# Kernel optimization log

Hardware: AMD Instinct MI355X
Metric: run time of the kernel (lower is better)

## Reference

```python
import math
import jax
import jax.numpy as jnp
from jax import lax

D_MODEL = 2048
BATCH = 2
SEQ = 4096
DEPTH = 4

GRID_W = 64
CTX_LEN = 256
N_MIXERS = 4
NORM_EPS = 1e-6
D_FF = 4 * D_MODEL
N_ADA = 6
FNO_GROUPS = 4
GMLP_CHUNK = 128
GMLP_HEADS = 16
GMLP_WIDTH = D_MODEL
DIFF_HEADS = 8
DIFF_HEAD_DIM = D_MODEL // DIFF_HEADS // 2
DIFF_BLOCK_Q = 128
ROPE_THETA = 10000.0
GLA_HEADS = 4
GLA_DK = D_MODEL // 2
GLA_DV = D_MODEL
GLA_DK_HEAD = GLA_DK // GLA_HEADS
GLA_DV_HEAD = GLA_DV // GLA_HEADS
GLA_GATE_RANK = 16
GLA_TAU = 16.0
GLA_CHUNK = 64
GLA_IN = 2 * GLA_DK + 2 * GLA_DV + 2 * GLA_GATE_RANK


def _layer_count(kind):
    return len(range(kind, DEPTH, N_MIXERS))


def _rmsnorm(x, g, eps=NORM_EPS):
    xf = x.astype(jnp.float32)
    y = xf * lax.rsqrt(jnp.mean(xf * xf, axis=-1, keepdims=True) + eps)
    return (y * g.astype(jnp.float32)).astype(x.dtype)


def _layernorm(x, g, b, eps=1e-5):
    xf = x.astype(jnp.float32)
    mu = jnp.mean(xf, axis=-1, keepdims=True)
    xc = xf - mu
    var = jnp.mean(xc * xc, axis=-1, keepdims=True)
    return (xc * lax.rsqrt(var + eps) * g.astype(jnp.float32) + b.astype(jnp.float32)).astype(x.dtype)


def _modulate(x, g, shift, scale):
    return _rmsnorm(x, g) * (1 + scale) + shift


def _sq_relu_mlp(h, w_in, w_out):
    return jnp.square(jax.nn.relu(h @ w_in)) @ w_out


def fourier_mix(h, w_out):
    b, n, d = h.shape
    hg = h.astype(jnp.float32).reshape(b, n, FNO_GROUPS, d // FNO_GROUPS)
    f = jnp.fft.fftn(hg, axes=(1, 3), norm='ortho').real
    return f.reshape(b, n, d).astype(h.dtype) @ w_out


def chunk_gmlp(h, w_in, ln_g, ln_b, w_s, b_s, w_out):
    b, n, _ = h.shape
    z = jax.nn.gelu(h @ w_in, approximate=False)
    u, v = jnp.split(z, 2, axis=-1)
    v = _layernorm(v, ln_g, ln_b)
    vc = v.reshape(b, n // GMLP_CHUNK, GMLP_CHUNK, GMLP_HEADS, GMLP_WIDTH // GMLP_HEADS)
    s = jnp.einsum('hpq,bcqhe->bcphe', w_s, vc) + b_s.T[:, :, None]
    return (u * s.reshape(b, n, GMLP_WIDTH)) @ w_out


def _axial_rope(n, head_dim):
    rows = n // GRID_W
    row = jnp.broadcast_to(jnp.arange(rows)[:, None], (rows, GRID_W)).reshape(-1).astype(jnp.float32)
    col = jnp.broadcast_to(jnp.arange(GRID_W)[None, :], (rows, GRID_W)).reshape(-1).astype(jnp.float32)
    n_freq = head_dim // 4
    inv = ROPE_THETA ** (-jnp.arange(n_freq, dtype=jnp.float32) / n_freq)
    ang = jnp.concatenate([row[:, None] * inv, col[:, None] * inv], axis=-1)
    return jnp.cos(ang), jnp.sin(ang)


def _apply_rope(x, cos, sin):
    x1, x2 = jnp.split(x, 2, axis=-1)
    cos = cos.astype(x.dtype)
    sin = sin.astype(x.dtype)
    return jnp.concatenate([x1 * cos - x2 * sin, x1 * sin + x2 * cos], axis=-1)


def diff_attention(hx, hc, w_in, lam_vecs, subln_g, w_out, lam_init):
    b, n, d = hx.shape
    nh, hd = DIFF_HEADS, DIFF_HEAD_DIM

    def qkv(h):
        l = h.shape[1]
        q, k, v = jnp.split(h @ w_in, 3, axis=-1)
        q = q.reshape(b, l, nh, 2, hd).transpose(0, 2, 3, 1, 4)
        k = k.reshape(b, l, nh, 2, hd).transpose(0, 2, 3, 1, 4)
        v = v.reshape(b, l, nh, 2 * hd).transpose(0, 2, 1, 3)
        return q, k, v

    qx, kx, vx = qkv(hx)
    qc, kc, vc = qkv(hc)
    cos, sin = _axial_rope(n, hd)
    qx = _apply_rope(qx, cos, sin)
    kx = _apply_rope(kx, cos, sin)
    lam = (jnp.exp(jnp.sum(lam_vecs[0].astype(jnp.float32) * lam_vecs[1].astype(jnp.float32)))
           - jnp.exp(jnp.sum(lam_vecs[2].astype(jnp.float32) * lam_vecs[3].astype(jnp.float32)))
           + lam_init)
    scale = hd ** -0.5

    def attend(q, k, v):
        s = jnp.einsum('bhcqd,bhckd->bhcqk', q, k, preferred_element_type=jnp.float32) * scale
        p = jax.nn.softmax(s, axis=-1)
        a = p[:, :, 0] - lam * p[:, :, 1]
        return jnp.einsum('bhqk,bhkv->bhqv', a.astype(v.dtype), v)

    oc = attend(qc, kc, vc)
    k_all = jnp.concatenate([kx, kc], axis=3)
    v_all = jnp.concatenate([vx, vc], axis=2)
    nb = n // DIFF_BLOCK_Q
    q_blocks = jnp.moveaxis(qx.reshape(b, nh, 2, nb, DIFF_BLOCK_Q, hd), 3, 0)
    ox = lax.map(lambda qb: attend(qb, k_all, v_all), q_blocks)
    ox = jnp.moveaxis(ox, 0, 2).reshape(b, nh, n, 2 * hd)

    def finish(o):
        o = _rmsnorm(o, subln_g) * (1 - lam_init)
        return o.transpose(0, 2, 1, 3).reshape(b, o.shape[2], d) @ w_out

    return finish(ox), finish(oc)


def _gla_scan(q, k, v, g, s0):
    b, nh, l, _ = q.shape
    nc = l // GLA_CHUNK
    mask = jnp.tril(jnp.ones((GLA_CHUNK, GLA_CHUNK), dtype=bool))

    def to_chunks(t):
        return jnp.moveaxis(t.reshape(b, nh, nc, GLA_CHUNK, t.shape[-1]), 2, 0)

    def step(s, inp):
        qc, kc, vc, gc = inp
        bcum = jnp.cumsum(gc, axis=-2)
        blast = bcum[..., -1:, :]
        q_dec = qc * jnp.exp(bcum)
        k_inv = kc * jnp.exp(-bcum)
        k_tail = kc * jnp.exp(blast - bcum)
        att = jnp.where(mask, jnp.einsum('bhtd,bhsd->bhts', q_dec, k_inv), 0.0)
        o = jnp.einsum('bhtd,bhdv->bhtv', q_dec, s) + jnp.einsum('bhts,bhsv->bhtv', att, vc)
        s_new = jnp.exp(blast)[..., 0, :, None] * s + jnp.einsum('bhsd,bhsv->bhdv', k_tail, vc)
        return s_new, o

    s_final, o = lax.scan(step, s0, (to_chunks(q), to_chunks(k), to_chunks(v), to_chunks(g)))
    return jnp.moveaxis(o, 0, 2).reshape(b, nh, l, v.shape[-1]), s_final


def _gla_final_state(k, v, g):
    bcum = jnp.cumsum(g, axis=2)
    return jnp.einsum('bhsd,bhsv->bhdv', k * jnp.exp(bcum[:, :, -1:] - bcum), v)


def gla_mix(hx, hc, w_in, w_gate_up, b_gate, norm_g, w_out, need_ctx_out):
    b = hx.shape[0]
    splits = [GLA_DK, 2 * GLA_DK, 2 * GLA_DK + GLA_DV, 2 * GLA_DK + 2 * GLA_DV,
              2 * GLA_DK + 2 * GLA_DV + GLA_GATE_RANK]

    def project(h):
        l = h.shape[1]

        def heads(t, e):
            return t.reshape(b, l, GLA_HEADS, e).transpose(0, 2, 1, 3).astype(jnp.float32)

        q, k, v, r, gd_f, gd_b = jnp.split(h @ w_in, splits, axis=-1)

        def log_gate(gd, j):
            z = (gd @ w_gate_up[j] + b_gate[j]).astype(jnp.float32)
            return heads(jax.nn.log_sigmoid(z) / GLA_TAU, GLA_DK_HEAD)

        q = heads(q, GLA_DK_HEAD) * (GLA_DK_HEAD ** -0.5)
        return q, heads(k, GLA_DK_HEAD), heads(v, GLA_DV_HEAD), r, log_gate(gd_f, 0), log_gate(gd_b, 1)

    def flip(t):
        return jnp.flip(t, axis=2)

    def finish(o, r):
        o = _rmsnorm(o.astype(r.dtype), norm_g)
        l = o.shape[2]
        o = o.transpose(0, 2, 1, 3).reshape(b, l, GLA_DV)
        return (o * jax.nn.silu(r)) @ w_out

    qx, kx, vx, rx, gfx, gbx = project(hx)
    qc, kc, vc, rc, gfc, gbc = project(hc)
    zeros = jnp.zeros((b, GLA_HEADS, GLA_DK_HEAD, GLA_DV_HEAD), jnp.float32)
    if need_ctx_out:
        oc_f, sc_f = _gla_scan(qc, kc, vc, gfc, zeros)
        oc_b, sc_b = _gla_scan(flip(qc), flip(kc), flip(vc), flip(gbc), zeros)
        oc = finish(oc_f + flip(oc_b), rc)
    else:
        sc_f = _gla_final_state(kc, vc, gfc)
        sc_b = _gla_final_state(flip(kc), flip(vc), flip(gbc))
        oc = None
    ox_f, _ = _gla_scan(qx, kx, vx, gfx, sc_f)
    ox_b, _ = _gla_scan(flip(qx), flip(kx), flip(vx), flip(gbx), sc_b)
    return finish(ox_f + flip(ox_b), rx), oc


def setup_inputs(seed: int = 0) -> dict:
    key = jax.random.key(seed)
    keys = iter(jax.random.split(key, 32))
    f32 = jnp.float32
    d = D_MODEL

    def nrm(shape, scale):
        return jax.random.normal(next(keys), shape, f32) * scale

    def gain(shape):
        return 1.0 + 0.05 * jax.random.normal(next(keys), shape, f32)

    n_a, n_b, n_c, n_d = (_layer_count(m) for m in range(N_MIXERS))
    return {
        'x': nrm((BATCH, SEQ, d), 1.0),
        'c': nrm((BATCH, d), 1.0),
        'ctx': nrm((BATCH, CTX_LEN, d), 1.0),
        'c_ctx': nrm((d,), 1.0),
        'w_ada': nrm((DEPTH, d, N_ADA * d), 0.5 * d ** -0.5),
        'b_ada': nrm((DEPTH, N_ADA * d), 0.02),
        'g_norm_mix': gain((DEPTH, d)),
        'g_norm_ffn': gain((DEPTH, d)),
        'w_ffn_in': nrm((DEPTH, d, D_FF), d ** -0.5),
        'w_ffn_out': nrm((DEPTH, D_FF, d), D_FF ** -0.5),
        'g_final': gain((d,)),
        'fno_w_out': nrm((n_a, d, d), d ** -0.5),
        'gmlp_w_in': nrm((n_b, d, 2 * GMLP_WIDTH), d ** -0.5),
        'gmlp_ln_g': gain((n_b, GMLP_WIDTH)),
        'gmlp_ln_b': nrm((n_b, GMLP_WIDTH), 0.02),
        'gmlp_w_s': nrm((n_b, GMLP_HEADS, GMLP_CHUNK, GMLP_CHUNK), GMLP_CHUNK ** -0.5),
        'gmlp_b_s': gain((n_b, GMLP_HEADS, GMLP_CHUNK)),
        'gmlp_w_out': nrm((n_b, GMLP_WIDTH, d), GMLP_WIDTH ** -0.5),
        'diff_w_in': nrm((n_c, d, 3 * d), d ** -0.5),
        'diff_lambda': nrm((n_c, 4, DIFF_HEAD_DIM), 0.1),
        'diff_subln_g': gain((n_c, 2 * DIFF_HEAD_DIM)),
        'diff_w_out': nrm((n_c, d, d), d ** -0.5),
        'gla_w_in': nrm((n_d, d, GLA_IN), d ** -0.5),
        'gla_w_gate_up': nrm((n_d, 2, GLA_GATE_RANK, GLA_DK), GLA_GATE_RANK ** -0.5),
        'gla_b_gate': nrm((n_d, 2, GLA_DK), 0.1),
        'gla_norm_g': gain((n_d, GLA_DV_HEAD)),
        'gla_w_out': nrm((n_d, GLA_DV, d), GLA_DV ** -0.5),
    }


def reference(x, c, ctx, c_ctx, w_ada, b_ada, g_norm_mix, g_norm_ffn, w_ffn_in, w_ffn_out, g_final,
              fno_w_out, gmlp_w_in, gmlp_ln_g, gmlp_ln_b, gmlp_w_s, gmlp_b_s, gmlp_w_out,
              diff_w_in, diff_lambda, diff_subln_g, diff_w_out,
              gla_w_in, gla_w_gate_up, gla_b_gate, gla_norm_g, gla_w_out):
    silu_c = jax.nn.silu(c)
    silu_cc = jax.nn.silu(c_ctx)
    for i in range(DEPTH):
        kind, j = i % N_MIXERS, i // N_MIXERS
        last = i == DEPTH - 1
        mod_x = (silu_c @ w_ada[i] + b_ada[i])[:, None, :]
        mod_c = silu_cc @ w_ada[i] + b_ada[i]
        sh1, sc1, ga1, sh2, sc2, ga2 = jnp.split(mod_x, N_ADA, axis=-1)
        ch1, cs1, cg1, ch2, cs2, cg2 = jnp.split(mod_c, N_ADA, axis=-1)
        hx = _modulate(x, g_norm_mix[i], sh1, sc1)
        hc = _modulate(ctx, g_norm_mix[i], ch1, cs1)
        if kind == 0:
            ox, oc = fourier_mix(hx, fno_w_out[j]), fourier_mix(hc, fno_w_out[j])
        elif kind == 1:
            gp = (gmlp_w_in[j], gmlp_ln_g[j], gmlp_ln_b[j], gmlp_w_s[j], gmlp_b_s[j], gmlp_w_out[j])
            ox, oc = chunk_gmlp(hx, *gp), chunk_gmlp(hc, *gp)
        elif kind == 2:
            lam_init = 0.8 - 0.6 * math.exp(-0.3 * i)
            ox, oc = diff_attention(hx, hc, diff_w_in[j], diff_lambda[j], diff_subln_g[j],
                                    diff_w_out[j], lam_init)
        else:
            ox, oc = gla_mix(hx, hc, gla_w_in[j], gla_w_gate_up[j], gla_b_gate[j], gla_norm_g[j],
                             gla_w_out[j], not last)
        x = x + ga1 * ox
        x = x + ga2 * _sq_relu_mlp(_modulate(x, g_norm_ffn[i], sh2, sc2), w_ffn_in[i], w_ffn_out[i])
        if not last:
            ctx = ctx + cg1 * oc
            ctx = ctx + cg2 * _sq_relu_mlp(_modulate(ctx, g_norm_ffn[i], ch2, cs2), w_ffn_in[i], w_ffn_out[i])
    return _rmsnorm(x, g_final)
```

## Files before the change

### kernel.hip

```cpp
#include <hip/hip_runtime.h>
#include <math.h>
#include <stdio.h>
#include <stdint.h>
constexpr int D = 2048, BATCH = 2, SEQ = 4096, CTX = 256, RB = SEQ + CTX, M = BATCH * RB, DFF = 8192;
constexpr int NMOD = 6 * D;
constexpr int LDH = DFF + 64;
#define LAS __attribute__((address_space(3)))
#define GAS __attribute__((address_space(1)))
typedef unsigned short bf16_t;
typedef short bf16x8 __attribute__((ext_vector_type(8)));
typedef float f32x4 __attribute__((ext_vector_type(4)));
typedef float f32x2 __attribute__((ext_vector_type(2)));
typedef float f32x16 __attribute__((ext_vector_type(16)));
typedef unsigned u32x4 __attribute__((ext_vector_type(4)));
typedef unsigned u32x2 __attribute__((ext_vector_type(2)));
typedef short s16x4 __attribute__((ext_vector_type(4)));

__device__ __forceinline__ unsigned cvt_pk_bf16(float lo, float hi) { unsigned r; asm volatile("v_cvt_pk_bf16_f32 %0, %1, %2" : "=v"(r) : "v"(lo), "v"(hi)); return r; }
__device__ __forceinline__ float bf2f(unsigned short h) { return __uint_as_float((unsigned)h << 16); }
__device__ __forceinline__ float bflo(unsigned w) { return __uint_as_float(w << 16); }
__device__ __forceinline__ float bfhi(unsigned w) { return __uint_as_float(w & 0xffff0000u); }
#define LDS_WAIT() asm volatile("s_waitcnt lgkmcnt(0)" ::: "memory")
#define VM_WAIT() asm volatile("s_waitcnt vmcnt(0)" ::: "memory")

__device__ __forceinline__ int mrow_of_tile(int pm) { const int b = pm >= 17 ? 1 : 0; const int t = pm - 17 * b; return t == 16 ? 2 : b; }

namespace pg8 {
constexpr int BM = 256, BK = 64, HALF = 128, HTB = HALF * BK * 2, STAGE_BYTES = 8 * HTB, NXCD = 8, WGM = 8;
__host__ __device__ __forceinline__ int lds_byte(int r, int c) { const int st = (r >> 4) * 2 + (c >> 5), rr = r & 15, cc = c & 31, ob = rr * 64 + cc * 2; return st * 1024 + (ob ^ (((ob >> 9) & 1) << 5)); }
__host__ __device__ __forceinline__ void stage_rc(int b, int& R, int& C) { const int st = b / 1024, sb = b % 1024, swz = sb ^ (((sb >> 9) & 1) << 5); R = (st >> 1) * 16 + swz / 64; C = (st & 1) * 32 + (swz % 64) / 2; }
__host__ __device__ __forceinline__ int perm32(int rho) { const int n = rho >> 4, i = rho & 15; return 8 * (i >> 2) + 4 * n + (i & 3); }

struct Unit { int pm, pn, z; size_t aoff, boff; };
struct Gemm { const bf16_t* A; const bf16_t* Bt; int lda, ldb, K; };

__device__ __forceinline__ bool static_tile(int i, int G, int c, int nM, int nN, int& pm, int& pn) {
    const int nwg = nM * nN; const long L = (long)i * G + c; if (L >= nwg) return false;
    int wgid = (int)L; { const int q = nwg / NXCD, r = nwg % NXCD, xcd = wgid % NXCD, off = wgid / NXCD; wgid = (xcd < r ? xcd * (q + 1) : r * (q + 1) + (xcd - r) * q) + off; }
    const int nig = WGM * nN, gid = wgid / nig, fm = gid * WGM, gsz = (nM - fm) < WGM ? (nM - fm) : WGM;
    pm = fm + ((wgid % nig) % gsz); pn = (wgid % nig) / gsz; return true;
}
struct Sched2D {
    int nM, nN, G, c, lda, ldb, skip_ctx, rep = 1;
    __device__ __forceinline__ bool next(int i, Unit& u) const {
        int pm, pn; if (!static_tile(rep == 2 ? (i >> 1) : i, G, c, nM, nN, pm, pn)) return false;
        if (skip_ctx) pm += (pm >= 16) ? 1 : 0;
        u.pm = pm; u.pn = pn; u.z = 0; u.aoff = (size_t)pm * BM * lda * 2; u.boff = (size_t)pn * BM * ldb * 2; return true;
    }
};

template <class Epi, class Sched, bool ALIGN_EPI>
__device__ __forceinline__ void gemm_phase(LAS unsigned char* lds, const Gemm g, const Sched& S, const Epi& E) {
    const int tid = threadIdx.x, wid = __builtin_amdgcn_readfirstlane(tid >> 6), lane = tid & 63, wr = wid >> 2, wc = wid & 3, fr = lane & 15, fq = lane >> 4;
    const int nt = g.K / BK;
    unsigned voffA[2], voffB[2];
#pragma unroll
    for (int i = 0; i < 2; ++i) { int R, C; stage_rc(tid * 16 + i * 8192, R, C); const int Rb = Epi::PERM ? ((R & ~31) + perm32(R & 31)) : R;
        voffA[i] = (unsigned)(R * g.lda + C) * 2u; voffB[i] = (unsigned)(Rb * g.ldb + C) * 2u; }
    const size_t kstep = (size_t)(BK * 2);
    const size_t hstepA = (size_t)HALF * g.lda * 2, hstepB = (size_t)HALF * g.ldb * 2;
    const unsigned ldsw = (unsigned)wid * 1024u;
    const int aoff = lds_byte(wr * 64 + fr, fq * 8), boff = lds_byte(wc * 32 + fr, fq * 8);
#define PG8_SA(b, h) (((b) * 2 + (h)) * HTB)
#define PG8_SB(b, h) ((4 + (b) * 2 + (h)) * HTB)
#define PG8_STAGE(bufoff, gbase, voff) do { _Pragma("unroll") for (int _i = 0; _i < 2; ++_i) \
        __builtin_amdgcn_global_load_lds((const unsigned*)((const char*)(gbase) + (voff)[_i]), (LAS unsigned*)(lds + (bufoff) + ldsw + _i * 8192), 16, 0, 0); } while (0)
#define PG8_LDA(dst, b, h) do { _Pragma("unroll") for (int m = 0; m < 4; ++m) _Pragma("unroll") for (int k = 0; k < 2; ++k) dst[m][k] = *(const LAS bf16x8*)(lds + PG8_SA(b, h) + aoff + m * 2048 + k * 1024); } while (0)
#define PG8_LDB(dst, b, h) do { _Pragma("unroll") for (int n = 0; n < 2; ++n) _Pragma("unroll") for (int k = 0; k < 2; ++k) dst[n][k] = *(const LAS bf16x8*)(lds + PG8_SB(b, h) + boff + n * 2048 + k * 1024); } while (0)
#define PG8_MMA(ai, bj, At, Bt) do { __builtin_amdgcn_s_setprio(1); _Pragma("unroll") for (int m = 0; m < 4; ++m) _Pragma("unroll") for (int n = 0; n < 2; ++n) _Pragma("unroll") for (int k = 0; k < 2; ++k) \
        acc[ai][bj][m][n] = __builtin_amdgcn_mfma_f32_16x16x32_bf16(Bt[n][k], At[m][k], acc[ai][bj][m][n], 0, 0, 0); __builtin_amdgcn_s_setprio(0); } while (0)
#define PG8_WAIT_V(n) asm volatile("s_waitcnt vmcnt(" #n ")" ::: "memory")
#define PG8_WAIT_L(n) asm volatile("s_waitcnt lgkmcnt(" #n ")" ::: "memory")
#define PG8_BAR __builtin_amdgcn_s_barrier()
#define PG8_SCHED __builtin_amdgcn_sched_barrier(0)
    Unit cur, nxt; int ui = 0;
    if (!S.next(0, cur)) return;
    f32x4 acc[2][2][4][2];
#pragma unroll
    for (int a = 0; a < 2; ++a)
#pragma unroll
        for (int b = 0; b < 2; ++b)
#pragma unroll
            for (int m = 0; m < 4; ++m)
#pragma unroll
                for (int n = 0; n < 2; ++n) acc[a][b][m][n] = (f32x4){0.f, 0.f, 0.f, 0.f};
    bf16x8 At[4][2], B0[2][2], B1[2][2];
    const char* cA = (const char*)g.A + cur.aoff; const char* cB = (const char*)g.Bt + cur.boff;
    PG8_STAGE(PG8_SB(0, 0), cB, voffB); PG8_STAGE(PG8_SB(0, 1), cB + hstepB, voffB); PG8_STAGE(PG8_SA(0, 0), cA, voffA); PG8_STAGE(PG8_SA(0, 1), cA + hstepA, voffA);
    if (wr == 1) PG8_BAR;
    PG8_WAIT_V(2); PG8_BAR;
    PG8_STAGE(PG8_SB(1, 0), cB + kstep, voffB); PG8_STAGE(PG8_SA(1, 0), cA + kstep, voffA); PG8_STAGE(PG8_SB(1, 1), cB + hstepB + kstep, voffB);
    PG8_WAIT_V(6); PG8_BAR;
    for (;;) {
        const bool has_next = S.next(ui + 1, nxt);
        const char* nA = has_next ? (const char*)g.A + nxt.aoff : cA; const char* nB = has_next ? (const char*)g.Bt + nxt.boff : cB;
        for (int t = 0; t < nt; t += 2) {
            const bool last = (t == nt - 2);
            const char* a1 = cA + (size_t)(t + 1) * kstep;
            const char* a2 = last ? nA : cA + (size_t)(t + 2) * kstep; const char* b2 = last ? nB : cB + (size_t)(t + 2) * kstep;
            const char* a3 = a2 + kstep; const char* b3 = b2 + kstep;
            PG8_LDB(B0, 0, 0); PG8_LDB(B1, 0, 1); PG8_SCHED; PG8_LDA(At, 0, 0); PG8_STAGE(PG8_SA(1, 1), a1 + hstepA, voffA);
            PG8_WAIT_V(8); PG8_WAIT_L(0); PG8_BAR; PG8_MMA(0, 0, At, B0); PG8_MMA(0, 1, At, B1); PG8_BAR; PG8_SCHED;
            PG8_LDA(At, 0, 1); PG8_STAGE(PG8_SB(0, 0), b2, voffB); PG8_STAGE(PG8_SB(0, 1), b2 + hstepB, voffB); PG8_STAGE(PG8_SA(0, 0), a2, voffA);
            PG8_WAIT_V(8); PG8_WAIT_L(0); PG8_BAR; PG8_MMA(1, 0, At, B0); PG8_MMA(1, 1, At, B1); PG8_BAR; PG8_SCHED;
            PG8_LDB(B0, 1, 0); PG8_LDB(B1, 1, 1); PG8_SCHED; PG8_LDA(At, 1, 0); PG8_STAGE(PG8_SA(0, 1), a2 + hstepA, voffA);
            PG8_WAIT_V(8); PG8_WAIT_L(0); PG8_BAR; PG8_MMA(0, 0, At, B0); PG8_MMA(0, 1, At, B1); PG8_BAR; PG8_SCHED;
            PG8_LDA(At, 1, 1); PG8_STAGE(PG8_SB(1, 0), b3, voffB); PG8_STAGE(PG8_SB(1, 1), b3 + hstepB, voffB); PG8_STAGE(PG8_SA(1, 0), a3, voffA);
            PG8_WAIT_V(8); PG8_WAIT_L(0); PG8_BAR; PG8_MMA(1, 0, At, B0); PG8_MMA(1, 1, At, B1); PG8_BAR; PG8_SCHED;
        }
        if constexpr (ALIGN_EPI) { if (wr == 0) PG8_BAR; }
        E(acc, cur, wr, wc, fr, fq);
        if (!has_next) break;
#pragma unroll
        for (int a = 0; a < 2; ++a)
#pragma unroll
            for (int b = 0; b < 2; ++b)
#pragma unroll
                for (int m = 0; m < 4; ++m)
#pragma unroll
                    for (int n = 0; n < 2; ++n) acc[a][b][m][n] = (f32x4){0.f, 0.f, 0.f, 0.f};
        cur = nxt; cA = nA; cB = nB; ++ui;
        if constexpr (ALIGN_EPI) { if (wr == 1) PG8_BAR; }
    }
    PG8_WAIT_V(0);
    if constexpr (!ALIGN_EPI) { if (wr == 0) PG8_BAR; }
    PG8_BAR;
#undef PG8_SA
#undef PG8_SB
#undef PG8_STAGE
#undef PG8_LDA
#undef PG8_LDB
#undef PG8_MMA
#undef PG8_WAIT_V
#undef PG8_WAIT_L
#undef PG8_BAR
#undef PG8_SCHED
}

__device__ __forceinline__ f32x2 gelu_pk(f32x2 v) {
    const f32x2 av = __builtin_elementwise_abs(v), d = av * 0.2316418882f + 1.0f;
    f32x2 t; t.x = __builtin_amdgcn_rcpf(d.x); t.y = __builtin_amdgcn_rcpf(d.y);
    f32x2 q = t * 0.5307027145f + (-0.7265760135f); q = q * t + 0.7107068705f; q = q * t + (-0.142248368f); q = q * t + 0.127414796f; q = q * t;
    const f32x2 s = (v * v) * (-0.72134752044f);
    f32x2 e; e.x = __builtin_amdgcn_exp2f(s.x); e.y = __builtin_amdgcn_exp2f(s.y);
    const f32x2 m = v * (q * e), r = v - m;
    f32x2 o; o.x = v.x < 0.f ? m.x : r.x; o.y = v.y < 0.f ? m.y : r.y; return o;
}
template <int ACT> struct EpiBf16 {
    static constexpr bool PERM = true;
    bf16_t* O; int ldc; float scale;
    __device__ __forceinline__ void operator()(const f32x4 (&acc)[2][2][4][2], const Unit& u, int wr, int wc, int fr, int fq) const {
        const int row0 = u.pm * BM + wr * 64 + fr, col0 = u.pn * BM + wc * 32 + 8 * fq;
#pragma unroll
        for (int ai = 0; ai < 2; ++ai)
#pragma unroll
            for (int m = 0; m < 4; ++m) { bf16_t* rowp = O + (size_t)(row0 + ai * HALF + m * 16) * ldc + col0;
#pragma unroll
                for (int bj = 0; bj < 2; ++bj) { f32x4 v0 = acc[ai][bj][m][0], v1 = acc[ai][bj][m][1];
                    if (ACT == 2) { v0 = __builtin_elementwise_max(v0, (f32x4){0.f, 0.f, 0.f, 0.f}); v1 = __builtin_elementwise_max(v1, (f32x4){0.f, 0.f, 0.f, 0.f}); v0 = v0 * v0; v1 = v1 * v1; }
                    else { v0 = v0 * scale; v1 = v1 * scale; }
                    u32x4 w; w.x = cvt_pk_bf16(v0[0], v0[1]); w.y = cvt_pk_bf16(v0[2], v0[3]); w.z = cvt_pk_bf16(v1[0], v1[1]); w.w = cvt_pk_bf16(v1[2], v1[3]);
                    *(u32x4*)(rowp + bj * HALF) = w; } }
    }
};
struct EpiResid {
    static constexpr bool PERM = false;
    float* X; const float* gate;
    __device__ __forceinline__ void operator()(const f32x4 (&acc)[2][2][4][2], const Unit& u, int wr, int wc, int fr, int fq) const {
        const int row0 = u.pm * BM + wr * 64 + fr, col0 = u.pn * BM + wc * 32 + 4 * fq;
        const float* gp = gate + (size_t)mrow_of_tile(u.pm) * NMOD + col0;
        f32x4 gv[2][2];
#pragma unroll
        for (int bj = 0; bj < 2; ++bj)
#pragma unroll
            for (int n = 0; n < 2; ++n) gv[bj][n] = *(const f32x4*)(gp + bj * HALF + n * 16);
#pragma unroll
        for (int ai = 0; ai < 2; ++ai)
#pragma unroll
            for (int m = 0; m < 4; ++m) { float* rowp = X + (size_t)(row0 + ai * HALF + m * 16) * D + col0;
#pragma unroll
                for (int bj = 0; bj < 2; ++bj)
#pragma unroll
                    for (int n = 0; n < 2; ++n) { f32x4* p = (f32x4*)(rowp + bj * HALF + n * 16); *p = *p + gv[bj][n] * acc[ai][bj][m][n]; } }
    }
};

template <bool STATS> struct EpiGeluStats {
    static constexpr bool PERM = true;
    bf16_t* O; int ldc; float* stats;
    __device__ __forceinline__ void operator()(const f32x4 (&acc)[2][2][4][2], const Unit& u, int wr, int wc, int fr, int fq) const {
        const int row0 = u.pm * BM + wr * 64 + fr, col0 = u.pn * BM + wc * 32 + 8 * fq;
        const bool st = STATS && (u.pn >= 8);
#pragma unroll
        for (int ai = 0; ai < 2; ++ai)
#pragma unroll
            for (int m = 0; m < 4; ++m) { const int row = row0 + ai * HALF + m * 16; bf16_t* rowp = O + (size_t)row * ldc + col0; float s = 0.f, q = 0.f;
#pragma unroll
                for (int bj = 0; bj < 2; ++bj) { f32x4 v0 = acc[ai][bj][m][0], v1 = acc[ai][bj][m][1];
                    f32x2 a = gelu_pk((f32x2){v0[0], v0[1]}), b = gelu_pk((f32x2){v0[2], v0[3]}), c = gelu_pk((f32x2){v1[0], v1[1]}), d = gelu_pk((f32x2){v1[2], v1[3]});
                    s += (a.x + a.y) + (b.x + b.y) + (c.x + c.y) + (d.x + d.y);
                    q += (a.x * a.x + a.y * a.y) + (b.x * b.x + b.y * b.y) + (c.x * c.x + c.y * c.y) + (d.x * d.x + d.y * d.y);
                    u32x4 w; w.x = cvt_pk_bf16(a.x, a.y); w.y = cvt_pk_bf16(b.x, b.y); w.z = cvt_pk_bf16(c.x, c.y); w.w = cvt_pk_bf16(d.x, d.y);
                    *(u32x4*)(rowp + bj * HALF) = w; }
                if (st) { s += __shfl_xor(s, 16); s += __shfl_xor(s, 32); q += __shfl_xor(q, 16); q += __shfl_xor(q, 32);
                    if (fq == 0) *(f32x2*)(stats + (((size_t)row * 8 + (u.pn - 8)) * 4 + wc) * 2) = (f32x2){s, q}; } }
    }
};
struct SchedChan {
    int G, c;
    __device__ __forceinline__ bool next(int i, Unit& u) const {
        const int L = i * G + c; if (L >= 544) return false;
        int b, g, pm, pn, ctx;
        if (L < 512) { ctx = 0; pn = L & 15; pm = (L >> 4) & 3; g = (L >> 6) & 3; b = L >> 8; }
        else { const int r = L - 512; ctx = 1; pn = 0; pm = r & 3; g = (r >> 2) & 3; b = r >> 4; }
        u.pm = pm; u.pn = pn; u.z = b | (g << 1) | (ctx << 3);
        u.aoff = (size_t)pm * BM * 512 * 2;
        u.boff = ((size_t)(b * RB + (ctx ? SEQ : pn * BM)) * D + g * 512) * 2;
        return true;
    }
};
struct EpiChan {
    static constexpr bool PERM = true;
    bf16_t* PB; bf16_t* PBc;
    __device__ __forceinline__ void operator()(const f32x4 (&acc)[2][2][4][2], const Unit& u, int wr, int wc, int fr, int fq) const {
        const int b = u.z & 1, g = (u.z >> 1) & 3, ctx = u.z >> 3;
        const int ldc = ctx ? 512 : LDH;
        bf16_t* base = (ctx ? PBc + (size_t)b * 2048 * 512 : PB + (size_t)b * 2048 * LDH) + (size_t)(g * 512 + (u.pm & 1) * 256) * ldc + (u.pm >> 1) * (ctx ? 256 : 4096) + u.pn * BM;
        const int row0 = wr * 64 + fr, col0 = wc * 32 + 8 * fq;
#pragma unroll
        for (int ai = 0; ai < 2; ++ai)
#pragma unroll
            for (int m = 0; m < 4; ++m) { bf16_t* rowp = base + (size_t)(row0 + ai * HALF + m * 16) * ldc + col0;
#pragma unroll
                for (int bj = 0; bj < 2; ++bj) { const f32x4 v0 = acc[ai][bj][m][0], v1 = acc[ai][bj][m][1];
                    u32x4 w; w.x = cvt_pk_bf16(v0[0], v0[1]); w.y = cvt_pk_bf16(v0[2], v0[3]); w.z = cvt_pk_bf16(v1[0], v1[1]); w.w = cvt_pk_bf16(v1[2], v1[3]);
                    *(u32x4*)(rowp + bj * HALF) = w; } }
    }
};
struct SchedPosL {
    int G, c, rep = 1;
    __device__ __forceinline__ bool next(int i, Unit& u) const {
        int pm, pn; if (!static_tile(rep == 2 ? (i >> 1) : i, G, c, 32, 8, pm, pn)) return false;
        const int b = pm >> 4; pm &= 15;
        u.pm = b * 17 + pm; u.pn = pn; u.z = b; u.aoff = (size_t)pm * BM * LDH * 2; u.boff = ((size_t)b * 2048 + pn * BM) * LDH * 2; return true;
    }
};
struct SchedPosC {
    int G, c;
    __device__ __forceinline__ bool next(int i, Unit& u) const {
        const int L = i * G + (G - 1 - c); if (L >= 16) return false;
        const int b = L >> 3, pn = L & 7;
        u.pm = b * 17 + 16; u.pn = pn; u.z = b; u.aoff = 0; u.boff = ((size_t)b * 2048 + pn * BM) * 512 * 2; return true;
    }
};

struct EpiQKV {
    static constexpr bool PERM = true;
    bf16_t* O; const float* rope;
    __device__ __forceinline__ void operator()(const f32x4 (&acc)[2][2][4][2], const Unit& u, int wr, int wc, int fr, int fq) const {
        const int rloc = wr * 64 + fr, col0 = u.pn * BM + wc * 32 + 8 * fq;
        const int mr = mrow_of_tile(u.pm); const bool dorope = (u.pn < 16) && (mr != 2);
        const int b = u.pm >= 17 ? 1 : 0, t0 = (u.pm - 17 * b) * BM; const int i0 = wc * 16 + 4 * fq;
        const float qs = (u.pn < 8) ? 0.12751743074602448f : 1.f;
#pragma unroll
        for (int ai = 0; ai < 2; ++ai)
#pragma unroll
            for (int m = 0; m < 4; ++m) { const int rl = rloc + ai * HALF + m * 16; bf16_t* rowp = O + (size_t)(u.pm * BM + rl) * 6144 + col0;
                f32x4 cs = {1.f, 1.f, 1.f, 1.f}, sn = {0.f, 0.f, 0.f, 0.f};
                if (dorope) { const int pos = t0 + rl; cs = *(const f32x4*)(rope + (size_t)pos * 64 + i0); sn = *(const f32x4*)(rope + (size_t)4096 * 64 + (size_t)pos * 64 + i0); }
                cs = cs * qs; sn = sn * qs;
#pragma unroll
                for (int bj = 0; bj < 2; ++bj) { const f32x4 v0 = acc[ai][bj][m][0], v1 = acc[ai][bj][m][1];
                    const float e0 = v0[0] * cs[0] - v0[1] * sn[0], o0 = v0[0] * sn[0] + v0[1] * cs[0];
                    const float e1 = v0[2] * cs[1] - v0[3] * sn[1], o1 = v0[2] * sn[1] + v0[3] * cs[1];
                    const float e2 = v1[0] * cs[2] - v1[1] * sn[2], o2 = v1[0] * sn[2] + v1[1] * cs[2];
                    const float e3 = v1[2] * cs[3] - v1[3] * sn[3], o3 = v1[2] * sn[3] + v1[3] * cs[3];
                    u32x4 w; w.x = cvt_pk_bf16(e0, o0); w.y = cvt_pk_bf16(e1, o1); w.z = cvt_pk_bf16(e2, o2); w.w = cvt_pk_bf16(e3, o3);
                    *(u32x4*)(rowp + bj * HALF) = w; } }
    }
};

struct EpiGla {
    static constexpr bool PERM = true;
    bf16_t* O; float* GD;
    __device__ __forceinline__ void operator()(const f32x4 (&acc)[2][2][4][2], const Unit& u, int wr, int wc, int fr, int fq) const {
        const int row0 = u.pm * BM + wr * 64 + fr, col0 = u.pn * BM + wc * 32 + 8 * fq;
        const bool gd = (u.pn == 24) && (wc == 0);
#pragma unroll
        for (int ai = 0; ai < 2; ++ai)
#pragma unroll
            for (int m = 0; m < 4; ++m) { const int row = row0 + ai * HALF + m * 16; bf16_t* rowp = O + (size_t)row * 6400 + col0;
#pragma unroll
                for (int bj = 0; bj < 2; ++bj) { const f32x4 v0 = acc[ai][bj][m][0], v1 = acc[ai][bj][m][1];
                    u32x4 w; w.x = cvt_pk_bf16(v0[0], v0[1]); w.y = cvt_pk_bf16(v0[2], v0[3]); w.z = cvt_pk_bf16(v1[0], v1[1]); w.w = cvt_pk_bf16(v1[2], v1[3]);
                    *(u32x4*)(rowp + bj * HALF) = w;
                    if (bj == 0 && gd) { *(f32x4*)(GD + (size_t)row * 32 + 8 * fq) = v0; *(f32x4*)(GD + (size_t)row * 32 + 8 * fq + 4) = v1; } } }
    }
};

struct SchedCtxSplit {
    int nN, KS, G, c, lda, ldb, kpiece;
    __device__ __forceinline__ bool next(int i, Unit& u) const {
        const int L = i * G + c; if (L >= 2 * nN * KS) return false;
        const int ks = L / (2 * nN), rem = L % (2 * nN), bt = rem / nN, pn = rem % nN;
        u.pm = bt ? 33 : 16; u.pn = pn; u.z = ks | (bt << 8);
        u.aoff = ((size_t)u.pm * BM * lda + (size_t)ks * kpiece) * 2; u.boff = ((size_t)pn * BM * ldb + (size_t)ks * kpiece) * 2; return true;
    }
};
struct EpiPartial {
    static constexpr bool PERM = false;
    float* PB;
    __device__ __forceinline__ void operator()(const f32x4 (&acc)[2][2][4][2], const Unit& u, int wr, int wc, int fr, int fq) const {
        const int ks = u.z & 255, bt = u.z >> 8;
        float* base = PB + ((size_t)ks * 512 + bt * 256 + wr * 64 + fr) * D + u.pn * BM + wc * 32 + 4 * fq;
#pragma unroll
        for (int ai = 0; ai < 2; ++ai)
#pragma unroll
            for (int m = 0; m < 4; ++m) { float* rowp = base + (size_t)(ai * HALF + m * 16) * D;
#pragma unroll
                for (int bj = 0; bj < 2; ++bj)
#pragma unroll
                    for (int n = 0; n < 2; ++n) *(f32x4*)(rowp + bj * HALF + n * 16) = acc[ai][bj][m][n]; }
    }
};
}

#define XB_TMO      128
#define XB_XCNT(j)  (256  + 64 * (j))
#define XB_XSUB(j)  (1280 + 64 * (j))
#define XB_XGEN(j)  (2304 + 64 * (j))
#define XB_TOP      3328
#define XB_TOPGEN   3392
#define XCD_BAR_WORDS 3456
#define XB_SPIN_CAP (1u << 18)
__device__ __forceinline__ unsigned xb_ld(unsigned* p)              { return __hip_atomic_load(p, __ATOMIC_RELAXED, __HIP_MEMORY_SCOPE_AGENT); }
__device__ __forceinline__ unsigned xb_add(unsigned* p, unsigned v) { return __hip_atomic_fetch_add(p, v, __ATOMIC_RELAXED, __HIP_MEMORY_SCOPE_AGENT); }
__device__ __forceinline__ unsigned xb_xcc_id() { return (unsigned)__builtin_amdgcn_s_getreg((3 << 11) | 20) & 0xFu; }
#define XB_SPIN(cond, bar) do { unsigned _sp = 0; while (cond) { __builtin_amdgcn_s_sleep(1); \
    if ((++_sp & 255u) == 0u) { if (xb_ld(&(bar)[XB_TMO])) break; if (_sp > XB_SPIN_CAP) { atomicAdd(&(bar)[XB_TMO], 1u); break; } } } } while (0)
struct XcdBarrier { unsigned* bar; unsigned x; volatile LAS unsigned* st; };
__device__ __forceinline__ XcdBarrier xcd_barrier_post(unsigned* bar, volatile LAS unsigned* st) {
    XcdBarrier b; b.bar = bar; b.x = xb_xcc_id(); b.st = st;
    if (threadIdx.x == 0) (void)xb_add(&bar[XB_XCNT(b.x)], 1u);
    return b;
}
__device__ __forceinline__ void xcd_barrier_complete(unsigned* bar, unsigned x, unsigned& nloc, unsigned& nx) {
    const unsigned G = gridDim.x * gridDim.y * gridDim.z;
    unsigned sum, cnt, mine, sp = 0u;
    for (;;) {
        sum = 0u; cnt = 0u; mine = 0u;
#pragma unroll
        for (unsigned j = 0; j < 16; ++j) { const unsigned c = xb_ld(&bar[XB_XCNT(j)]); sum += c; cnt += (c > 0u) ? 1u : 0u; mine = (j == x) ? c : mine; }
        if (sum == G) break;
        __builtin_amdgcn_s_sleep(1);
        if ((++sp & 255u) == 0u) { if (xb_ld(&bar[XB_TMO])) break; if (sp > XB_SPIN_CAP) { atomicAdd(&bar[XB_TMO], 1u); break; } }
    }
    nloc = mine > 0u ? mine : 1u; nx = cnt > 0u ? cnt : 1u;
}
__device__ __forceinline__ void xcd_barrier(const XcdBarrier& b) {
    asm volatile("s_waitcnt vmcnt(0)" ::: "memory");
    __syncthreads();
    if (threadIdx.x == 0) {
        unsigned* bar = b.bar;
        __builtin_amdgcn_s_waitcnt(0);
        unsigned nloc = b.st[0], nx = b.st[1];
        if (nloc == 0u) { xcd_barrier_complete(bar, b.x, nloc, nx); b.st[0] = nloc; b.st[1] = nx; }
        const unsigned old = xb_add(&bar[XB_XSUB(b.x)], 1u);
        const unsigned gen = old / nloc;
        if (old + 1u == (gen + 1u) * nloc) {
            __builtin_amdgcn_fence(__ATOMIC_RELEASE, "agent");
            asm volatile("s_waitcnt vmcnt(0)" ::: "memory");
            const unsigned og = xb_add(&bar[XB_TOP], 1u);
            const unsigned tg = og / nx;
            if (og + 1u == (tg + 1u) * nx) xb_add(&bar[XB_TOPGEN], 1u);
            else XB_SPIN(xb_ld(&bar[XB_TOPGEN]) == tg, bar);
            __builtin_amdgcn_fence(__ATOMIC_ACQUIRE, "agent");
            xb_add(&bar[XB_XGEN(b.x)], 1u);
            asm volatile("s_waitcnt vmcnt(0)" ::: "memory");
        } else {
            XB_SPIN(xb_ld(&bar[XB_XGEN(b.x)]) == gen, bar);
            __builtin_amdgcn_fence(__ATOMIC_ACQUIRE, "agent");
            asm volatile("s_waitcnt vmcnt(0)" ::: "memory");
        }
    }
    __syncthreads();
}
constexpr size_t MiB = 1u << 20;
constexpr size_t WS_CTL = 0, CTL_ZERO_BYTES = 4 * MiB;
constexpr size_t WS_MOD = 1 * MiB;
constexpr size_t WS_WIN_T = 4 * MiB;
constexpr size_t WS_WOUT_T = WS_WIN_T + 128 * MiB;
constexpr size_t WS_FNO_T = WS_WOUT_T + 130 * MiB;
constexpr size_t WS_GMIN_T = WS_FNO_T + 8 * MiB;
constexpr size_t WS_GMOUT_T = WS_GMIN_T + 16 * MiB;
constexpr size_t WS_DFIN_T = WS_GMOUT_T + 8 * MiB;
constexpr size_t WS_DFOUT_T = WS_DFIN_T + 24 * MiB;
constexpr size_t WS_GLIN_T = WS_DFOUT_T + 8 * MiB;
constexpr size_t WS_GLOUT_T = WS_GLIN_T + 25 * MiB;
constexpr size_t WS_TC = WS_GLOUT_T + 8 * MiB;
constexpr size_t WS_PT = WS_TC + 1 * MiB;
constexpr size_t WS_PC = WS_PT + 65 * MiB;
constexpr size_t WS_ROPE = WS_PC + 1 * MiB;
constexpr size_t WS_GMWS = WS_ROPE + 2 * MiB;
constexpr size_t WS_XR = WS_GMWS + 1 * MiB;
constexpr size_t WS_H = WS_XR + 68 * MiB;
constexpr size_t WS_BIG = WS_H + 34 * MiB;
constexpr size_t WS_A2 = WS_BIG + 138 * MiB;
constexpr size_t WS_F1 = WS_A2 + 34 * MiB;
constexpr size_t WS_F2 = WS_F1 + 68 * MiB;
constexpr size_t WS_LNS = WS_F1;
constexpr size_t WS_G1 = WS_F2 + 68 * MiB;
constexpr size_t WS_NAIVE = WS_G1 + 128 * MiB;
constexpr size_t WS_END_MK = WS_NAIVE;

constexpr int NWAVES = 8;
constexpr int RING_BYTES = 131072, LDS_BYTES = 163840, MISC_OFF = LDS_BYTES - 1024;

struct Args { const float* in[27]; float* out; unsigned char* ws; int ph_lo, ph_hi, li, pad; };

struct Frame {
    LAS unsigned char* lds; volatile LAS unsigned* MISC; unsigned* ctl;
    int tid, lane, wave, vcu, G;
};
__device__ __forceinline__ float wave_sum(float v) {
#pragma unroll
    for (int o = 1; o < 64; o <<= 1) v += __shfl_xor(v, o);
    return v;
}
__device__ __forceinline__ unsigned f2bf(float f) { unsigned u = __float_as_uint(f); return (u + 0x7fffu + ((u >> 16) & 1u)) >> 16; }
__device__ __forceinline__ unsigned pk2(float lo, float hi) { return f2bf(lo) | (f2bf(hi) << 16); }

template <int MAP>
__device__ __forceinline__ void transpose_item(const float* W, int K, int N, bf16_t* WT, int ldt, LAS float* scr, int item, int lane) {
    const int nblk = N / 32, kb = item / nblk, nb = item % nblk, k0 = 64 * kb, n0 = 32 * nb;
#pragma unroll 8
    for (int i = 0; i < 32; ++i) { const int kk = 2 * i + (lane >> 5); scr[kk * 33 + (lane & 31)] = W[(size_t)(k0 + kk) * N + n0 + (lane & 31)]; }
    LDS_WAIT(); asm volatile("" ::: "memory");
    const int c = lane & 7;
#pragma unroll
    for (int j = 0; j < 4; ++j) { const int n = (lane >> 3) + 8 * j; const LAS float* s = scr + (8 * c) * 33 + n;
        u32x4 o; o.x = pk2(s[0 * 33], s[1 * 33]); o.y = pk2(s[2 * 33], s[3 * 33]); o.z = pk2(s[4 * 33], s[5 * 33]); o.w = pk2(s[6 * 33], s[7 * 33]);
        int nn = n0 + n;
        if (MAP == 1) { if (nn < 4096) { const int blk = nn >> 7, w = nn & 127, sgn = w >> 6, i2 = w & 63; nn = blk * 128 + 2 * i2 + sgn; } }
        *(u32x4*)(WT + (size_t)nn * ldt + k0 + 8 * c) = o; }
    LDS_WAIT(); asm volatile("" ::: "memory");
}
template <int MAP>
__device__ __forceinline__ void transpose_all(Frame& F, const float* W, int K, int N, bf16_t* WT, int ldt = 0) {
    if (ldt == 0) ldt = K;
    LAS float* scr = (LAS float*)(F.lds + F.wave * 16384);
    const int gw = F.vcu * NWAVES + F.wave, NGW = F.G * NWAVES, nitems = (K / 64) * (N / 32);
    for (int it = gw; it < nitems; it += NGW) transpose_item<MAP>(W, K, N, WT, ldt, scr, it, F.lane);
}

__device__ __forceinline__ void phase_prologue(Frame& F, const Args& a) {
    unsigned char* ws = a.ws;
    const int gw = F.vcu * NWAVES + F.wave, NGW = F.G * NWAVES, lane = F.lane;
    {
        float* XR = (float*)(ws + WS_XR);
        for (int row = gw; row < M; row += NGW) {
            const int b = row >= RB ? 1 : 0, t = row - b * RB;
            const float* src = t < SEQ ? a.in[0] + (size_t)(b * SEQ + t) * D : a.in[2] + (size_t)(b * CTX + (t - SEQ)) * D;
            const f32x4* s4 = (const f32x4*)src + lane; f32x4* d4 = (f32x4*)(XR + (size_t)row * D) + lane;
#pragma unroll
            for (int j = 0; j < 8; ++j) d4[64 * j] = s4[64 * j];
        }
    }
    if (F.vcu < 192) {
        float* MOD = (float*)(ws + WS_MOD);
        const float* c = a.in[1]; const float* cc = a.in[3]; const float* wa = a.in[4]; const float* ba = a.in[5];
        const int l = F.vcu / 48, jg = F.vcu % 48, col = jg * 256 + 4 * lane, w = F.wave;
        const float* wp = wa + ((size_t)l * D + w * 256) * NMOD + col;
        f32x4 a0 = {0.f, 0.f, 0.f, 0.f}, a1 = a0, a2 = a0;
#pragma unroll 8
        for (int k = 0; k < 256; ++k) {
            const f32x4 wv = *(const f32x4*)(wp + (size_t)k * NMOD);
            const int kk = w * 256 + k;
            float c0 = c[kk], c1 = c[D + kk], c2 = cc[kk];
            c0 = c0 / (1.f + __expf(-c0)); c1 = c1 / (1.f + __expf(-c1)); c2 = c2 / (1.f + __expf(-c2));
            a0 = a0 + wv * c0; a1 = a1 + wv * c1; a2 = a2 + wv * c2;
        }
        LAS float* part = (LAS float*)F.lds;
        *(LAS f32x4*)(part + (w * 3 + 0) * 256 + 4 * lane) = a0; *(LAS f32x4*)(part + (w * 3 + 1) * 256 + 4 * lane) = a1; *(LAS f32x4*)(part + (w * 3 + 2) * 256 + 4 * lane) = a2;
        __syncthreads();
        for (int i = F.tid; i < 768; i += NWAVES * 64) { const int r = i >> 8, cj = i & 255; float sacc = ba[(size_t)l * NMOD + jg * 256 + cj];
#pragma unroll
            for (int ww = 0; ww < 8; ++ww) sacc += part[(ww * 3 + r) * 256 + cj];
            MOD[((size_t)l * 3 + r) * NMOD + jg * 256 + cj] = sacc; }
        __syncthreads();
    }
    for (int l = 0; l < 4; ++l) {
        transpose_all<0>(F, a.in[8] + (size_t)l * D * DFF, D, DFF, (bf16_t*)(ws + WS_WIN_T) + (size_t)l * DFF * D);
        transpose_all<0>(F, a.in[9] + (size_t)l * DFF * D, DFF, D, (bf16_t*)(ws + WS_WOUT_T) + (size_t)l * LDH * D, LDH);
    }
    transpose_all<0>(F, a.in[11], D, D, (bf16_t*)(ws + WS_FNO_T));
    transpose_all<0>(F, a.in[12], D, 4096, (bf16_t*)(ws + WS_GMIN_T));
    transpose_all<0>(F, a.in[17], D, D, (bf16_t*)(ws + WS_GMOUT_T));
    transpose_all<1>(F, a.in[18], D, 6144, (bf16_t*)(ws + WS_DFIN_T));
    transpose_all<0>(F, a.in[21], D, D, (bf16_t*)(ws + WS_DFOUT_T));
    transpose_all<0>(F, a.in[22], D, 6176, (bf16_t*)(ws + WS_GLIN_T));
    transpose_all<0>(F, a.in[26], D, D, (bf16_t*)(ws + WS_GLOUT_T));
    {
        u32x4* z = (u32x4*)((bf16_t*)(ws + WS_GLIN_T) + (size_t)6176 * D);
        const int n16 = 224 * D * 2 / 16;
        for (int i = gw * 64 + lane; i < n16; i += NGW * 64) z[i] = (u32x4){0u, 0u, 0u, 0u};
    }
    {
        bf16_t* TC = (bf16_t*)(ws + WS_TC); bf16_t* PT = (bf16_t*)(ws + WS_PT); bf16_t* PC = (bf16_t*)(ws + WS_PC);
        const int gt = gw * 64 + lane, NT = NGW * 64;
        for (int i = gt; i < 4096 * 8192 / 8; i += NT) {
            const int k = i >> 10, j0 = (i & 1023) * 8; const bool isn = j0 >= 4096; const int n0 = j0 & 4095; unsigned w[4];
#pragma unroll
            for (int e = 0; e < 8; e += 2) { float s0, c0, s1, c1; sincospif((float)((k * (n0 + e)) & 4095) * (1.f / 2048.f), &s0, &c0); sincospif((float)((k * (n0 + e + 1)) & 4095) * (1.f / 2048.f), &s1, &c1);
                w[e >> 1] = isn ? pk2(-s0, -s1) : pk2(c0, c1); }
            *(u32x4*)(PT + (size_t)k * LDH + j0) = (u32x4){w[0], w[1], w[2], w[3]};
        }
        for (int i = gt; i < 1024 * 512 / 8; i += NT) {
            const int r = i >> 6, c0 = (i & 63) * 8; const bool isn = r >= 512; const int rr = r & 511; unsigned w[4];
#pragma unroll
            for (int e = 0; e < 8; e += 2) { float s0, cc0, s1, cc1; sincospif((float)((rr * (c0 + e)) & 511) * (1.f / 256.f), &s0, &cc0); sincospif((float)((rr * (c0 + e + 1)) & 511) * (1.f / 256.f), &s1, &cc1);
                w[e >> 1] = isn ? pk2(s0, s1) : pk2(cc0, cc1); }
            *(u32x4*)(TC + (size_t)r * 512 + c0) = (u32x4){w[0], w[1], w[2], w[3]};
        }
        for (int i = gt; i < 256 * 512 / 8; i += NT) {
            const int k = i >> 6, j0 = (i & 63) * 8; const bool isn = j0 >= 256; const int n0 = j0 & 255; unsigned w[4];
#pragma unroll
            for (int e = 0; e < 8; e += 2) { float s0, c0, s1, c1; sincospif((float)((k * (n0 + e)) & 255) * (1.f / 128.f), &s0, &c0); sincospif((float)((k * (n0 + e + 1)) & 255) * (1.f / 128.f), &s1, &c1);
                w[e >> 1] = isn ? pk2(-s0, -s1) : pk2(c0, c1); }
            *(u32x4*)(PC + (size_t)k * 512 + j0) = (u32x4){w[0], w[1], w[2], w[3]};
        }
        {
            float* rc = (float*)(ws + WS_ROPE); float* rs = rc + 4096 * 64;
            for (int i = gt; i < 4096 * 64; i += NT) { const int pos = i >> 6, j = i & 63; const float inv = powf(10000.f, -(float)(j & 31) * (1.f / 32.f));
                const float ang = (float)(j < 32 ? (pos >> 6) : (pos & 63)) * inv; float sn, cs; sincosf(ang, &sn, &cs); rc[i] = cs; rs[i] = sn; }
        }
        const float* wsf = a.in[15]; bf16_t* wsb = (bf16_t*)(ws + WS_GMWS);
        for (int i = gt; i < 16 * 128 * 128 / 8; i += NT) { const f32x4 x0 = *(const f32x4*)(wsf + (size_t)i * 8), x1 = *(const f32x4*)(wsf + (size_t)i * 8 + 4);
            *(u32x4*)(wsb + (size_t)i * 8) = (u32x4){pk2(x0.x, x0.y), pk2(x0.z, x0.w), pk2(x1.x, x1.y), pk2(x1.z, x1.w)}; }
    }
}

__device__ __forceinline__ void phase_modulate(Frame& F, float* X, const float* g, const float* shift, const float* scale, bf16_t* H, bool skip_ctx, const float* pend = nullptr, int pend_ks = 0, const float* pgate = nullptr) {
    const int gw = F.vcu * NWAVES + F.wave, NGW = F.G * NWAVES, lane = F.lane;
    for (int row = gw; row < M; row += NGW) {
        const int mr = mrow_of_tile(row >> 8);
        if (skip_ctx && mr == 2) continue;
        f32x4* xr = (f32x4*)(X + (size_t)row * D) + lane;
        f32x4 v[8]; float s = 0.f;
#pragma unroll
        for (int j = 0; j < 8; ++j) v[j] = xr[64 * j];
        if (pend && mr == 2) {
            const int b = row >= RB ? 1 : 0, cr = b * 256 + (row - b * RB - SEQ);
            f32x4 ps[8];
#pragma unroll
            for (int j = 0; j < 8; ++j) ps[j] = (f32x4){0.f, 0.f, 0.f, 0.f};
            for (int ks = 0; ks < pend_ks; ++ks) { const f32x4* pp = (const f32x4*)(pend + ((size_t)ks * 512 + cr) * D) + lane;
#pragma unroll
                for (int j = 0; j < 8; ++j) ps[j] = ps[j] + pp[64 * j]; }
            const f32x4* pg4 = (const f32x4*)(pgate + (size_t)2 * NMOD) + lane;
#pragma unroll
            for (int j = 0; j < 8; ++j) { v[j] = v[j] + pg4[64 * j] * ps[j]; xr[64 * j] = v[j]; }
        }
#pragma unroll
        for (int j = 0; j < 8; ++j) s += (v[j].x * v[j].x + v[j].y * v[j].y) + (v[j].z * v[j].z + v[j].w * v[j].w);
        const float r = rsqrtf(wave_sum(s) * (1.f / D) + 1e-6f);
        const f32x4* g4 = (const f32x4*)g + lane; const f32x4* sc4 = (const f32x4*)(scale + (size_t)mr * NMOD) + lane; const f32x4* sh4 = (const f32x4*)(shift + (size_t)mr * NMOD) + lane;
        u32x2* o8 = (u32x2*)(H + (size_t)row * D) + lane;
#pragma unroll
        for (int j = 0; j < 8; ++j) { const f32x4 o = v[j] * r * g4[64 * j] * (sc4[64 * j] + 1.f) + sh4[64 * j];
            u32x2 w; w.x = cvt_pk_bf16(o.x, o.y); w.y = cvt_pk_bf16(o.z, o.w); o8[64 * j] = w; }
    }
}
__device__ __forceinline__ void phase_final(Frame& F, const float* X, const float* g, float* out) {
    const int gw = F.vcu * NWAVES + F.wave, NGW = F.G * NWAVES, lane = F.lane;
    for (int orow = gw; orow < BATCH * SEQ; orow += NGW) {
        const int b = orow >> 12, t = orow & 4095;
        const f32x4* xr = (const f32x4*)(X + (size_t)(b * RB + t) * D) + lane;
        f32x4 v[8]; float s = 0.f;
#pragma unroll
        for (int j = 0; j < 8; ++j) { v[j] = xr[64 * j]; s += (v[j].x * v[j].x + v[j].y * v[j].y) + (v[j].z * v[j].z + v[j].w * v[j].w); }
        const float r = rsqrtf(wave_sum(s) * (1.f / D) + 1e-6f);
        const f32x4* g4 = (const f32x4*)g + lane; f32x4* o4 = (f32x4*)(out + (size_t)orow * D) + lane;
#pragma unroll
        for (int j = 0; j < 8; ++j) o4[64 * j] = v[j] * r * g4[64 * j];
    }
}

__device__ __forceinline__ void phase_spatial(Frame& F, const bf16_t* Z, const float* LNS, const float* ln_g, const float* ln_b, const bf16_t* WsB, const float* b_s, bf16_t* OUT) {
    LAS bf16_t* VT = (LAS bf16_t*)(F.lds); LAS float* S = (LAS float*)(F.lds + 36864); LAS float* ST = (LAS float*)(F.lds + 104448);
    const int tid = F.tid, lane = F.lane, w = F.wave, l32 = lane & 31, hi = lane >> 5;
    for (int unit = F.vcu; unit < 68 * 16; unit += F.G) {
        const int chunk = unit >> 4, h = unit & 15; const int row0 = chunk * 128;
        if (tid < 128) { float sm = 0.f, sq = 0.f; const f32x2* pp = (const f32x2*)(LNS + (size_t)(row0 + tid) * 64);
#pragma unroll
            for (int j = 0; j < 32; ++j) { const f32x2 t = pp[j]; sm += t.x; sq += t.y; }
            const float mu = sm * (1.f / 2048.f); const float var = sq * (1.f / 2048.f) - mu * mu;
            ST[tid * 2] = mu; ST[tid * 2 + 1] = rsqrtf(fmaxf(var, 0.f) + 1e-5f); }
        __syncthreads();
#pragma unroll
        for (int i = 0; i < 4; ++i) { const int idx = tid + 512 * i, q = idx >> 4, e8 = (idx & 15) * 8;
            const u32x4 raw = *(const u32x4*)(Z + (size_t)(row0 + q) * 4096 + 2048 + h * 128 + e8);
            const float mu = ST[q * 2], rs = ST[q * 2 + 1];
            const f32x4 g0 = *(const f32x4*)(ln_g + h * 128 + e8), g1 = *(const f32x4*)(ln_g + h * 128 + e8 + 4), b0 = *(const f32x4*)(ln_b + h * 128 + e8), b1 = *(const f32x4*)(ln_b + h * 128 + e8 + 4);
            float v[8] = {bflo(raw.x), bfhi(raw.x), bflo(raw.y), bfhi(raw.y), bflo(raw.z), bfhi(raw.z), bflo(raw.w), bfhi(raw.w)};
            const float gg[8] = {g0.x, g0.y, g0.z, g0.w, g1.x, g1.y, g1.z, g1.w}, bb[8] = {b0.x, b0.y, b0.z, b0.w, b1.x, b1.y, b1.z, b1.w};
#pragma unroll
            for (int j = 0; j < 8; ++j) { const float o = (v[j] - mu) * rs * gg[j] + bb[j]; VT[(e8 + j) * 136 + q] = (bf16_t)f2bf(o); } }
        __syncthreads();
        const int pt = w >> 1, et0 = (w & 1) * 2;
        f32x16 acc0 = {}, acc1 = {};
        const bf16_t* Ap = WsB + ((size_t)h * 128 + pt * 32 + l32) * 128 + hi * 8;
#pragma unroll
        for (int ks = 0; ks < 8; ++ks) {
            const bf16x8 af = *(const bf16x8*)(Ap + ks * 16);
            const bf16x8 b0 = *(const LAS bf16x8*)(VT + (et0 * 32 + l32) * 136 + ks * 16 + hi * 8);
            const bf16x8 b1 = *(const LAS bf16x8*)(VT + ((et0 + 1) * 32 + l32) * 136 + ks * 16 + hi * 8);
            acc0 = __builtin_amdgcn_mfma_f32_32x32x16_bf16(af, b0, acc0, 0, 0, 0);
            acc1 = __builtin_amdgcn_mfma_f32_32x32x16_bf16(af, b1, acc1, 0, 0, 0);
        }
#pragma unroll
        for (int r = 0; r < 16; ++r) { const int p = pt * 32 + (r & 3) + 8 * (r >> 2) + 4 * hi; const float bs = b_s[h * 128 + p];
            S[p * 132 + et0 * 32 + l32] = acc0[r] + bs; S[p * 132 + (et0 + 1) * 32 + l32] = acc1[r] + bs; }
        __syncthreads();
#pragma unroll
        for (int i = 0; i < 4; ++i) { const int idx = tid + 512 * i, p = idx >> 4, e8 = (idx & 15) * 8;
            const u32x4 raw = *(const u32x4*)(Z + (size_t)(row0 + p) * 4096 + h * 128 + e8);
            const LAS float* sp = S + p * 132 + e8;
            u32x4 o; o.x = cvt_pk_bf16(bflo(raw.x) * sp[0], bfhi(raw.x) * sp[1]); o.y = cvt_pk_bf16(bflo(raw.y) * sp[2], bfhi(raw.y) * sp[3]);
            o.z = cvt_pk_bf16(bflo(raw.z) * sp[4], bfhi(raw.z) * sp[5]); o.w = cvt_pk_bf16(bflo(raw.w) * sp[6], bfhi(raw.w) * sp[7]);
            *(u32x4*)(OUT + (size_t)(row0 + p) * D + h * 128 + e8) = o; }
        __syncthreads();
    }
}

__device__ __forceinline__ void phase_lnstats(Frame& F, const bf16_t* Z, float* LNS) {
    const int gw = F.vcu * NWAVES + F.wave, NGW = F.G * NWAVES, lane = F.lane;
    for (int row = gw; row < M; row += NGW) {
        const u32x4* zr = (const u32x4*)(Z + (size_t)row * 4096 + 2048) + lane; float s = 0.f, q = 0.f;
#pragma unroll
        for (int j = 0; j < 4; ++j) { const u32x4 r = zr[64 * j]; const float v[8] = {bflo(r.x), bfhi(r.x), bflo(r.y), bfhi(r.y), bflo(r.z), bfhi(r.z), bflo(r.w), bfhi(r.w)};
#pragma unroll
            for (int e = 0; e < 8; ++e) { s += v[e]; q += v[e] * v[e]; } }
        s = wave_sum(s); q = wave_sum(q);
        if (lane < 32) *(f32x2*)(LNS + (size_t)row * 64 + lane * 2) = lane == 0 ? (f32x2){s, q} : (f32x2){0.f, 0.f};
    }
}
namespace attn2 {
using bf16 = unsigned short;
constexpr float THR2 = 11.5f;
#define KSWZ(row, colB) ((row) * 256 + ((colB) ^ (((row) & 7) << 4)))
#define SBAR() __builtin_amdgcn_sched_barrier(0)
__device__ __forceinline__ int crow(int r, int hi) { return (r & 3) + 8 * (r >> 2) + 4 * hi; }
__device__ __forceinline__ unsigned cvtpk(float lo, float hi) { unsigned r; asm volatile("v_cvt_pk_bf16_f32 %0, %1, %2" : "=v"(r) : "v"(lo), "v"(hi)); return r; }
__device__ __forceinline__ int v_rd_base(int lane) { return ((lane & 3) << 3) | (((lane >> 2) & 3) << 6) | (((lane >> 4) & 1) << 5) | (((lane >> 5) & 1) << 8); }
constexpr int v_rd_off(int d0, int ks, int half) { return (d0 >> 2) * 16384 + (d0 & 3) * 512 + ks * 4096 + half * 2048; }
template <int OFF> __device__ __forceinline__ s16x4 tr_read(int vb) {
  s16x4 r; asm volatile("ds_read_b64_tr_b16 %0, %1 offset:%2" : "=&v"(r) : "v"(vb), "i"(OFF) : "memory"); return r;
}
template <int D0, int HF> __device__ __forceinline__ void pv_half(f32x16& od, int vb, bf16x8 paA, bf16x8 paB) {
  const s16x4 l0 = tr_read<v_rd_off(D0, 2 * HF, 0)>(vb), h0 = tr_read<v_rd_off(D0, 2 * HF, 1)>(vb), l1 = tr_read<v_rd_off(D0, 2 * HF + 1, 0)>(vb), h1 = tr_read<v_rd_off(D0, 2 * HF + 1, 1)>(vb);
  asm volatile("s_waitcnt lgkmcnt(0)" ::: "memory"); SBAR();
#define PK(L, H) (bf16x8){L[0], L[1], L[2], L[3], H[0], H[1], H[2], H[3]}
  od = __builtin_amdgcn_mfma_f32_32x32x16_bf16(paA, PK(l0, h0), od, 0, 0, 0);
  od = __builtin_amdgcn_mfma_f32_32x32x16_bf16(paB, PK(l1, h1), od, 0, 0, 0);
#undef PK
}
__device__ __forceinline__ void unit(const bf16* __restrict__ Qb, const bf16* __restrict__ Kb, const bf16* __restrict__ Vb, bf16* __restrict__ Ob, int seq, float lam, const float* __restrict__ gsub, LAS unsigned char* lds) {
  const int tid = threadIdx.x, wid = __builtin_amdgcn_readfirstlane(tid >> 6), lane = tid & 63, r32 = lane & 31, hi = lane >> 5, comp = wid >> 2, wq = wid & 3;
  LAS float* wsf = (LAS float*)(lds + 131072) + wid * 64;
  float m_reg = -1e30f, l_reg = 0.f; f32x16 o[8] = {}; bf16x8 qr[8];
  { const bf16* Qw = Qb + (long)(wq * 32 + r32) * 6144 + comp * 128 + hi * 8;
#pragma unroll
    for (int d0 = 0; d0 < 8; ++d0) qr[d0] = *reinterpret_cast<const bf16x8*>(Qw + d0 * 16); }
  const int mat = wid >> 1; const bf16* sbase = (mat < 2) ? Kb + mat * 128 : Vb + (mat - 2) * 128;
  unsigned s0; int dodd;
  if (mat < 2) { const int ce = ((lane & 15) ^ (lane >> 4)) * 8; s0 = (unsigned)(((wid & 1) * 32 + (lane >> 4)) * 6144 + ce); dodd = (ce & 32) ? -32 : 32; }
  else { s0 = (unsigned)(((wid & 1) * 32 + ((lane >> 4) & 1) * 8 + ((lane >> 2) & 3)) * 6144 + (lane >> 5) * 32 + (lane & 3) * 8); dodd = 64; }
  const int rstep1 = (mat < 2) ? 4 * 6144 : 0, rstepV2 = (mat < 2) ? 0 : 4 * 6144, rstepV4 = (mat < 2) ? 0 : 16 * 6144;
#define SOFF(i) (s0 + (unsigned)((i) * rstep1 + (((i) >> 1) & 1) * rstepV2 + (((i) >> 2) & 1) * rstepV4 + ((i) & 1) * dodd))
#define ISSUE(t, buf) do { const bf16* _s = sbase + (long)(t) * 64 * 6144; _Pragma("unroll") for (int _i = 0; _i < 8; ++_i) \
    __builtin_amdgcn_global_load_lds((const unsigned*)(_s + SOFF(_i)), (LAS unsigned*)(lds + (buf) * 65536 + wid * 8192 + _i * 1024), 16, 0, 0); } while (0)
  int kbase[4];
#pragma unroll
  for (int q = 0; q < 4; ++q) kbase[q] = r32 * 256 + ((q * 32 + hi * 16) ^ ((r32 & 7) << 4));
  const int NT = seq >> 6;
  ISSUE(0, 0); asm volatile("s_waitcnt vmcnt(0)" ::: "memory"); __syncthreads();
  for (int j = 0; j < NT; ++j) {
    const int buf = j & 1;
    if (j + 1 < NT) ISSUE(j + 1, buf ^ 1);
    const LAS unsigned char* Ks = lds + buf * 65536 + comp * 16384;
    const int vb = (int)(uintptr_t)(lds + buf * 65536 + 32768) + v_rd_base(lane);
#pragma unroll
    for (int hf = 0; hf < 2; ++hf) {
      f32x16 p = {};
#pragma unroll
      for (int d0 = 0; d0 < 8; ++d0) { const bf16x8 b0 = *reinterpret_cast<const LAS bf16x8*>(Ks + kbase[d0 & 3] + (d0 >> 2) * 128 + hf * 8192);
        p = __builtin_amdgcn_mfma_f32_32x32x16_bf16(b0, qr[d0], p, 0, 0, 0); }
      float pmax = p[0];
#pragma unroll
      for (int r = 1; r < 16; ++r) pmax = fmaxf(pmax, p[r]);
      { auto rr = __builtin_amdgcn_permlane32_swap(__float_as_uint(pmax), __float_as_uint(pmax), false, false); pmax = fmaxf(__uint_as_float(rr[0]), __uint_as_float(rr[1])); }
      float mn, alpha;
      if (__builtin_expect(__all(pmax - m_reg <= THR2), 1)) { mn = m_reg; alpha = 1.f; }
      else { mn = fmaxf(m_reg, pmax); alpha = __builtin_amdgcn_exp2f(m_reg - mn); m_reg = mn; }
      float ps = 0.f;
#pragma unroll
      for (int r = 0; r < 16; ++r) { p[r] = __builtin_amdgcn_exp2f(p[r] - mn); ps += p[r]; }
      { auto rr = __builtin_amdgcn_permlane32_swap(__float_as_uint(ps), __float_as_uint(ps), false, false); ps = __uint_as_float(rr[0]) + __uint_as_float(rr[1]); }
      l_reg = l_reg * alpha + ps;
      bf16x8 paA, paB;
#define PK4(P, BASE, OUT) do { unsigned a0 = cvtpk(P[BASE + 0], P[BASE + 1]), a1 = cvtpk(P[BASE + 2], P[BASE + 3]);   \
      unsigned b0_ = cvtpk(P[BASE + 4], P[BASE + 5]), b1_ = cvtpk(P[BASE + 6], P[BASE + 7]);                              \
      auto r0 = __builtin_amdgcn_permlane32_swap(a0, b0_, false, false); auto r1 = __builtin_amdgcn_permlane32_swap(a1, b1_, false, false); \
      u32x4 w_ = {r0[0], r1[0], r0[1], r1[1]}; OUT = *reinterpret_cast<bf16x8*>(&w_); } while (0)
      PK4(p, 0, paA); PK4(p, 8, paB);
#undef PK4
      if (__any(alpha < 1.f)) { if (hi == 0) wsf[r32] = alpha; asm volatile("s_waitcnt lgkmcnt(0)" ::: "memory");
#pragma unroll
        for (int d = 0; d < 8; ++d)
#pragma unroll
          for (int r = 0; r < 16; ++r) o[d][r] *= wsf[crow(r, hi)]; }
      if (hf == 0) { pv_half<0, 0>(o[0], vb, paA, paB); pv_half<1, 0>(o[1], vb, paA, paB); pv_half<2, 0>(o[2], vb, paA, paB); pv_half<3, 0>(o[3], vb, paA, paB);
                     pv_half<4, 0>(o[4], vb, paA, paB); pv_half<5, 0>(o[5], vb, paA, paB); pv_half<6, 0>(o[6], vb, paA, paB); pv_half<7, 0>(o[7], vb, paA, paB); }
      else         { pv_half<0, 1>(o[0], vb, paA, paB); pv_half<1, 1>(o[1], vb, paA, paB); pv_half<2, 1>(o[2], vb, paA, paB); pv_half<3, 1>(o[3], vb, paA, paB);
                     pv_half<4, 1>(o[4], vb, paA, paB); pv_half<5, 1>(o[5], vb, paA, paB); pv_half<6, 1>(o[6], vb, paA, paB); pv_half<7, 1>(o[7], vb, paA, paB); }
    }
    asm volatile("s_waitcnt vmcnt(0)" ::: "memory"); __syncthreads();
  }
#undef ISSUE
#undef SOFF
  if (hi == 0) wsf[r32] = l_reg; asm volatile("s_waitcnt lgkmcnt(0)" ::: "memory");
  LAS float* X = (LAS float*)(lds + wq * 32768);
  if (comp == 1) {
#pragma unroll
    for (int r = 0; r < 16; ++r) { const float ri = __builtin_amdgcn_rcpf(wsf[crow(r, hi)]);
#pragma unroll
      for (int d = 0; d < 8; ++d) X[crow(r, hi) * 256 + d * 32 + r32] = o[d][r] * ri; }
  }
  __syncthreads();
  if (comp == 0) {
#pragma unroll
    for (int r = 0; r < 16; ++r) { const float ri = __builtin_amdgcn_rcpf(wsf[crow(r, hi)]);
#pragma unroll
      for (int d = 0; d < 8; ++d) { LAS float* xp = X + crow(r, hi) * 256 + d * 32 + r32; *xp = o[d][r] * ri - lam * (*xp); } }
    asm volatile("s_waitcnt lgkmcnt(0)" ::: "memory");
    const int row = lane >> 1, half = lane & 1; const LAS float* xr = X + row * 256 + half * 128; float ssq = 0.f;
#pragma unroll 8
    for (int i = 0; i < 32; ++i) { const f32x4 v = *(const LAS f32x4*)(xr + ((i + row) & 31) * 4); ssq += (v.x * v.x + v.y * v.y) + (v.z * v.z + v.w * v.w); }
    ssq += __shfl_xor(ssq, 1);
    const float sc = rsqrtf(ssq * (1.f / 256.f) + 1e-6f) * (1.f - 0.47071301834358414f);
    bf16* orow = Ob + (long)(wq * 32 + row) * 2048 + half * 128;
#pragma unroll 4
    for (int i = 0; i < 16; ++i) { const int c8 = ((i + row) & 15) * 8; const f32x4 v0 = *(const LAS f32x4*)(xr + c8), v1 = *(const LAS f32x4*)(xr + c8 + 4);
      const f32x4 g0 = *(const f32x4*)(gsub + half * 128 + c8), g1 = *(const f32x4*)(gsub + half * 128 + c8 + 4);
      *(u32x4*)(orow + c8) = (u32x4){cvtpk(v0.x * sc * g0.x, v0.y * sc * g0.y), cvtpk(v0.z * sc * g0.z, v0.w * sc * g0.w), cvtpk(v1.x * sc * g1.x, v1.y * sc * g1.y), cvtpk(v1.z * sc * g1.z, v1.w * sc * g1.w)}; }
  }
  __syncthreads();
}
#undef KSWZ
#undef SBAR
}

__device__ __forceinline__ void phase_attention2(Frame& F, const bf16_t* QKV, const float* lamv, const float* gsub, bf16_t* OUT, int rep = 1) {
    const int lane = F.lane;
    const float d0 = wave_sum(lamv[lane] * lamv[128 + lane] + lamv[64 + lane] * lamv[192 + lane]);
    const float d1 = wave_sum(lamv[256 + lane] * lamv[384 + lane] + lamv[320 + lane] * lamv[448 + lane]);
    const float lam = expf(d0) - expf(d1) + 0.47071301834358414f;
    for (int it = 0;; ++it) { const int L = (it / rep) * F.G + (int)blockIdx.x; if (L >= 544) break;
        int b, h, seq; long krow0, qrow0;
        if (L < 512) { const int qb = L & 31; h = (L >> 5) & 7; b = L >> 8; seq = RB; krow0 = (long)b * RB; qrow0 = krow0 + qb * 128; }
        else { const int r = L - 512; const int qb = r & 1; h = (r >> 1) & 7; b = r >> 4; seq = CTX; krow0 = (long)b * RB + SEQ; qrow0 = krow0 + qb * 128; }
        attn2::unit(QKV + qrow0 * 6144 + h * 256, QKV + krow0 * 6144 + 2048 + h * 256, QKV + krow0 * 6144 + 4096 + h * 256, OUT + qrow0 * 2048 + h * 256, seq, lam, gsub, F.lds);
    }
}
constexpr size_t G_QD = WS_G1, G_KT = WS_G1 + 34 * MiB, G_VT = WS_G1 + 68 * MiB, G_ATT = WS_G1 + 102 * MiB, G_DEC = WS_G1 + 111 * MiB, G_GD = WS_G1 + 113 * MiB;
__device__ __forceinline__ void phase_gla_pre(Frame& F, const bf16_t* P, const float* GD, const float* wup, const float* bgate, unsigned char* ws, int rep = 1) {
    LAS bf16_t* QDs = (LAS bf16_t*)(F.lds); LAS bf16_t* KIs = (LAS bf16_t*)(F.lds + 33792); LAS float* gds = (LAS float*)(F.lds + 67584); LAS float* tot = (LAS float*)(F.lds + 71680);
    bf16_t* QD = (bf16_t*)(ws + G_QD); bf16_t* KT = (bf16_t*)(ws + G_KT); bf16_t* VT = (bf16_t*)(ws + G_VT); bf16_t* ATT = (bf16_t*)(ws + G_ATT); float* DEC = (float*)(ws + G_DEC);
    const int tid = F.tid, lane = F.lane, w = F.wave, d = tid & 255, th = tid >> 8;
    for (int it = 0;; ++it) { const int unit = (it / rep) * F.G + F.vcu; if (unit >= 1088) break;
        const int dir = unit & 1, h = (unit >> 1) & 3, uidx = unit >> 3; const int b = uidx >= 68 ? 1 : 0, c = uidx - 68 * b; const bool isctx = c >= 64;
        const size_t row0 = (size_t)b * RB + (size_t)c * 64;
        { const int t = tid >> 3, r2 = (tid & 7) * 2; const f32x2 gv = *(const f32x2*)(GD + (row0 + t) * 32 + dir * 16 + r2); gds[t * 16 + r2] = gv.x; gds[t * 16 + r2 + 1] = gv.y; }
        float wu[16];
#pragma unroll
        for (int r = 0; r < 16; ++r) wu[r] = wup[(size_t)(dir * 16 + r) * 1024 + h * 256 + d];
        const float bgv = bgate[dir * 1024 + h * 256 + d];
        if (dir == 0) {
            u32x4 pk[8];
#pragma unroll
            for (int s8 = 0; s8 < 8; ++s8) { unsigned short e[8];
#pragma unroll
                for (int j = 0; j < 8; ++j) e[j] = P[(row0 + s8 * 8 + j) * 6400 + 2048 + h * 512 + tid];
                pk[s8] = (u32x4){(unsigned)e[0] | ((unsigned)e[1] << 16), (unsigned)e[2] | ((unsigned)e[3] << 16), (unsigned)e[4] | ((unsigned)e[5] << 16), (unsigned)e[6] | ((unsigned)e[7] << 16)}; }
            u32x4* dst = (u32x4*)(VT + ((size_t)uidx * 2048 + h * 512 + tid) * 64);
#pragma unroll
            for (int s8 = 0; s8 < 8; ++s8) dst[s8] = pk[s8];
        }
        __syncthreads();
        float bc[32]; float run = 0.f;
#pragma unroll
        for (int i = 0; i < 32; ++i) { const int t = th * 32 + i; float z = bgv;
#pragma unroll
            for (int r = 0; r < 16; ++r) z = fmaf(gds[t * 16 + r], wu[r], z);
            bc[i] = (fminf(z, 0.f) - log1pf(__expf(-fabsf(z)))) * 0.0625f; }
        if (dir == 0) {
#pragma unroll
            for (int i = 0; i < 32; ++i) { run += bc[i]; bc[i] = run; }
        } else {
#pragma unroll
            for (int i = 31; i >= 0; --i) { run += bc[i]; bc[i] = run; }
        }
        tot[th * 256 + d] = run;
        __syncthreads();
        const float t0v = tot[d], t1v = tot[256 + d]; const float blast = t0v + t1v;
        const float addv = (dir == 0) ? (th == 1 ? t0v : 0.f) : (th == 0 ? t1v : 0.f);
        unsigned ktp[16];
#pragma unroll
        for (int i = 0; i < 32; i += 2) {
            float kt2[2];
#pragma unroll
            for (int e = 0; e < 2; ++e) { const int t = th * 32 + i + e; const float bcum = bc[i + e] + addv;
                const float qv = bf2f(P[(row0 + t) * 6400 + h * 256 + d]), kv = bf2f(P[(row0 + t) * 6400 + 1024 + h * 256 + d]);
                const float ex = __expf(bcum); const float qd = qv * 0.0625f * ex, ki = kv * __expf(-bcum); kt2[e] = kv * __expf(blast - bcum);
                const bf16_t qb = (bf16_t)f2bf(qd);
                QDs[t * 264 + d] = qb; KIs[t * 264 + d] = (bf16_t)f2bf(ki);
                if (!isctx) QD[((size_t)dir * M + row0 + t) * 1024 + h * 256 + d] = qb; }
            ktp[i >> 1] = cvt_pk_bf16(kt2[0], kt2[1]);
        }
        { u32x4* dst = (u32x4*)(KT + ((((size_t)dir * 136 + uidx) * 4 + h) * 256 + d) * 64 + th * 32);
#pragma unroll
          for (int j = 0; j < 4; ++j) dst[j] = (u32x4){ktp[4 * j], ktp[4 * j + 1], ktp[4 * j + 2], ktp[4 * j + 3]}; }
        if (th == 0) DEC[(((size_t)dir * 136 + uidx) * 4 + h) * 256 + d] = __expf(blast);
        __syncthreads();
        if (!isctx) {
            const int fr = lane & 15, fq = lane >> 4;
#pragma unroll
            for (int tl = 0; tl < 2; ++tl) { const int tile = 2 * w + tl, ti = tile >> 2, si = tile & 3; f32x4 acc = {0.f, 0.f, 0.f, 0.f};
#pragma unroll
                for (int ks = 0; ks < 8; ++ks) { const bf16x8 af = *(const LAS bf16x8*)(QDs + (ti * 16 + fr) * 264 + ks * 32 + fq * 8), bfr = *(const LAS bf16x8*)(KIs + (si * 16 + fr) * 264 + ks * 32 + fq * 8);
                    acc = __builtin_amdgcn_mfma_f32_16x16x32_bf16(af, bfr, acc, 0, 0, 0); }
                bf16_t* ap = ATT + ((((size_t)dir * 136 + uidx) * 4 + h) * 64) * 64;
#pragma unroll
                for (int i = 0; i < 4; ++i) { const int t = ti * 16 + 4 * fq + i, s = si * 16 + fr; const bool keep = dir == 0 ? (s <= t) : (s >= t);
                    ap[t * 64 + s] = (bf16_t)f2bf(keep ? acc[i] : 0.f); } }
        }
        __syncthreads();
    }
}
__device__ __forceinline__ void phase_gla_scan(Frame& F, unsigned char* ws, float* O0, float* O1, int rep = 1) {
    LAS bf16_t* QDs = (LAS bf16_t*)(F.lds); LAS bf16_t* KTs = (LAS bf16_t*)(F.lds + 33792); LAS bf16_t* VTs = (LAS bf16_t*)(F.lds + 70656); LAS bf16_t* ATs = (LAS bf16_t*)(F.lds + 75264);
    LAS float* DECs = (LAS float*)(F.lds + 84480); LAS float* PART = (LAS float*)(F.lds + 85504);
    const bf16_t* QD = (const bf16_t*)(ws + G_QD); const bf16_t* KT = (const bf16_t*)(ws + G_KT); const bf16_t* VT = (const bf16_t*)(ws + G_VT); const bf16_t* ATT = (const bf16_t*)(ws + G_ATT); const float* DEC = (const float*)(ws + G_DEC);
    const int tid = F.tid, lane = F.lane, w = F.wave, l32 = lane & 31, hi = lane >> 5;
    for (int it = 0;; ++it) { const int L = (it / rep) * F.G + (int)blockIdx.x; if (L >= 256) break;
        const int slice = L & 15, combo = L >> 4, dir = combo & 1, h = (combo >> 1) & 3, b = combo >> 3;
        float* Od = dir ? O1 : O0;
        f32x16 S = {};
        u32x4 rq[4], rk[4], rv, ra, rd;
        rv = (u32x4){0u, 0u, 0u, 0u}; rd = rv;
#define GLA_LOAD(j) do { const int cc = dir == 0 ? ((j) < 4 ? 64 + (j) : (j) - 4) : 67 - (j); const int uidx = b * 68 + cc; const size_t row0 = (size_t)b * RB + (size_t)cc * 64; \
            const size_t kb = (((size_t)dir * 136 + uidx) * 4 + h); \
            _Pragma("unroll") for (int i = 0; i < 4; ++i) { const int idx = tid + 512 * i; rq[i] = *(const u32x4*)(QD + ((size_t)dir * M + row0 + (idx >> 5)) * 1024 + h * 256 + (idx & 31) * 8); \
                rk[i] = *(const u32x4*)(KT + kb * 16384 + (size_t)idx * 8); } \
            if (tid < 256) rv = *(const u32x4*)(VT + ((size_t)uidx * 2048 + h * 512 + slice * 32 + (tid >> 3)) * 64 + (tid & 7) * 8); \
            ra = *(const u32x4*)(ATT + kb * 4096 + (size_t)tid * 8); \
            if (tid < 64) rd = *(const u32x4*)(DEC + kb * 256 + tid * 4); } while (0)
        GLA_LOAD(0);
        for (int j = 0; j < 68; ++j) {
            const int cc = dir == 0 ? (j < 4 ? 64 + j : j - 4) : 67 - j; const bool isctx = cc >= 64; const size_t row0 = (size_t)b * RB + (size_t)cc * 64;
#pragma unroll
            for (int i = 0; i < 4; ++i) { const int idx = tid + 512 * i; *(LAS u32x4*)(QDs + (idx >> 5) * 264 + (idx & 31) * 8) = rq[i]; *(LAS u32x4*)(KTs + (idx >> 3) * 72 + (idx & 7) * 8) = rk[i]; }
            if (tid < 256) *(LAS u32x4*)(VTs + (tid >> 3) * 72 + (tid & 7) * 8) = rv;
            *(LAS u32x4*)(ATs + (tid >> 3) * 72 + (tid & 7) * 8) = ra;
            if (tid < 64) *(LAS u32x4*)(DECs + tid * 4) = rd;
            __syncthreads();
            if (j + 1 < 68) GLA_LOAD(j + 1);
            bf16x8 vb[4];
#pragma unroll
            for (int ks = 0; ks < 4; ++ks) vb[ks] = *(const LAS bf16x8*)(VTs + l32 * 72 + ks * 16 + hi * 8);
            if (!isctx) {
                bf16x8 sb[2];
#pragma unroll
                for (int jj = 0; jj < 2; ++jj) { u32x4 t4 = {cvt_pk_bf16(S[8 * jj + 0], S[8 * jj + 1]), cvt_pk_bf16(S[8 * jj + 2], S[8 * jj + 3]), cvt_pk_bf16(S[8 * jj + 4], S[8 * jj + 5]), cvt_pk_bf16(S[8 * jj + 6], S[8 * jj + 7])};
                    sb[jj] = *reinterpret_cast<bf16x8*>(&t4); }
                f32x16 ao[2] = {};
#pragma unroll
                for (int tt = 0; tt < 2; ++tt)
#pragma unroll
                    for (int jj = 0; jj < 2; ++jj) { const LAS bf16_t* qp = QDs + (tt * 32 + l32) * 264 + 32 * w + 16 * jj + 4 * hi;
                        const u32x2 lo = *(const LAS u32x2*)qp, hi2 = *(const LAS u32x2*)(qp + 8); u32x4 a4 = {lo.x, lo.y, hi2.x, hi2.y};
                        ao[tt] = __builtin_amdgcn_mfma_f32_32x32x16_bf16(*reinterpret_cast<bf16x8*>(&a4), sb[jj], ao[tt], 0, 0, 0); }
                if (w < 2) {
#pragma unroll
                    for (int ks = 0; ks < 4; ++ks) { const bf16x8 af = *(const LAS bf16x8*)(ATs + (w * 32 + l32) * 72 + ks * 16 + hi * 8);
                        if (w == 0) ao[0] = __builtin_amdgcn_mfma_f32_32x32x16_bf16(af, vb[ks], ao[0], 0, 0, 0); else ao[1] = __builtin_amdgcn_mfma_f32_32x32x16_bf16(af, vb[ks], ao[1], 0, 0, 0); }
                }
#pragma unroll
                for (int tt = 0; tt < 2; ++tt)
#pragma unroll
                    for (int r = 0; r < 16; ++r) PART[(w * 64 + tt * 32 + (r & 3) + 8 * (r >> 2) + 4 * hi) * 32 + l32] = ao[tt][r];
            }
#pragma unroll
            for (int r = 0; r < 16; ++r) S[r] *= DECs[32 * w + (r & 3) + 8 * (r >> 2) + 4 * hi];
#pragma unroll
            for (int ks = 0; ks < 4; ++ks) { const bf16x8 af = *(const LAS bf16x8*)(KTs + (32 * w + l32) * 72 + ks * 16 + hi * 8);
                S = __builtin_amdgcn_mfma_f32_32x32x16_bf16(af, vb[ks], S, 0, 0, 0); }
            __syncthreads();
            if (!isctx) { const int t = tid >> 3, v4 = (tid & 7) * 4; f32x4 acc = *(const LAS f32x4*)(PART + t * 32 + v4);
#pragma unroll
                for (int ww = 1; ww < 8; ++ww) acc = acc + *(const LAS f32x4*)(PART + (ww * 64 + t) * 32 + v4);
                *(f32x4*)(Od + (row0 + t) * D + h * 512 + slice * 32 + v4) = acc; }
        }
#undef GLA_LOAD
        __syncthreads();
    }
}
__device__ __forceinline__ void phase_gla_finish(Frame& F, const float* O0, const float* O1, const bf16_t* P, const float* g, bf16_t* OUT) {
    const int gw = F.vcu * NWAVES + F.wave, NGW = F.G * NWAVES, lane = F.lane;
    const f32x4 ga = *(const f32x4*)(g + 8 * lane), gb = *(const f32x4*)(g + 8 * lane + 4);
    for (int lr = gw; lr < BATCH * SEQ; lr += NGW) {
        const size_t row = (size_t)(lr >> 12) * RB + (lr & 4095);
#pragma unroll
        for (int h = 0; h < 4; ++h) {
            const size_t o = row * D + h * 512 + 8 * lane;
            const f32x4 a0 = *(const f32x4*)(O0 + o) + *(const f32x4*)(O1 + o), a1 = *(const f32x4*)(O0 + o + 4) + *(const f32x4*)(O1 + o + 4);
            const float ss = wave_sum((a0.x * a0.x + a0.y * a0.y) + (a0.z * a0.z + a0.w * a0.w) + (a1.x * a1.x + a1.y * a1.y) + (a1.z * a1.z + a1.w * a1.w));
            const float rn = rsqrtf(ss * (1.f / 512.f) + 1e-6f);
            const u32x4 rr = *(const u32x4*)(P + row * 6400 + 4096 + h * 512 + 8 * lane);
            const float rv[8] = {bflo(rr.x), bfhi(rr.x), bflo(rr.y), bfhi(rr.y), bflo(rr.z), bfhi(rr.z), bflo(rr.w), bfhi(rr.w)};
            float y[8] = {a0.x * ga.x, a0.y * ga.y, a0.z * ga.z, a0.w * ga.w, a1.x * gb.x, a1.y * gb.y, a1.z * gb.z, a1.w * gb.w};
#pragma unroll
            for (int e = 0; e < 8; ++e) y[e] = y[e] * rn * (rv[e] / (1.f + __expf(-rv[e])));
            *(u32x4*)(OUT + o) = (u32x4){cvt_pk_bf16(y[0], y[1]), cvt_pk_bf16(y[2], y[3]), cvt_pk_bf16(y[4], y[5]), cvt_pk_bf16(y[6], y[7])};
        }
    }
}
enum { PH_PRO = 0, L0_MOD = 1, L0_CH = 2, L0_POS = 3, L0_OUT = 4, L0_FMOD = 5, L0_FIN = 6, L0_FOUT = 7,
       L1_MOD = 8, L1_IN = 9, L1_SP = 10, L1_OUT = 11, L1_FMOD = 12, L1_FIN = 13, L1_FOUT = 14,
       L2_MOD = 15, L2_QKV = 16, L2_ATT = 17, L2_CMB = 18, L2_OUT = 19, L2_FMOD = 20, L2_FIN = 21, L2_FOUT = 22,
       L3_MOD = 23, L3_IN = 24, L3_G1 = 25, L3_G2 = 26, L3_FSH = 27, L3_OUT = 28, L3_FMOD = 29, L3_FIN = 30, L3_FOUT = 31, PH_FINAL = 32, NPH = 33 };

__global__ void __launch_bounds__(NWAVES * 64, 2) mk_fwd(Args args) {
    extern __shared__ __attribute__((aligned(16))) unsigned char lds_raw[];
    Frame F;
    F.lds = (LAS unsigned char*)lds_raw; F.MISC = (volatile LAS unsigned*)(F.lds + MISC_OFF);
    F.tid = threadIdx.x; F.lane = F.tid & 63; F.wave = __builtin_amdgcn_readfirstlane(F.tid >> 6);
    F.G = gridDim.x; { const int bx = blockIdx.x; F.vcu = (F.G % 8 == 0) ? (bx % 8) * (F.G / 8) + bx / 8 : bx; }
    unsigned char* ws = args.ws; F.ctl = (unsigned*)(ws + WS_CTL);
    for (int u = F.tid; u < (LDS_BYTES - MISC_OFF) / 4; u += NWAVES * 64) ((LAS unsigned*)(F.lds + MISC_OFF))[u] = 0u;
    __syncthreads();
    const int lo = args.ph_lo, hi = args.ph_hi;
    XcdBarrier bar; bar.bar = F.ctl + args.li * XCD_BAR_WORDS; bar.x = 0; bar.st = F.MISC + 8;
    if (hi - lo > 1) bar = xcd_barrier_post(F.ctl + args.li * XCD_BAR_WORDS, F.MISC + 8);
#define IN(k) (lo <= (k) && (k) < hi)
#ifndef REP_BAR
#define REP_BAR 1
#endif
#define SEAM(k) do { if (IN(k) && IN((k) + 1)) { xcd_barrier(bar); if (REP_BAR == 2) xcd_barrier(bar); } } while (0)
#ifndef REP_POS
#define REP_POS 1
#endif
#ifndef REP_FIN
#define REP_FIN 1
#endif
#ifndef REP_MIXIN
#define REP_MIXIN 1
#endif
#ifndef REP_ATT
#define REP_ATT 1
#endif
#ifndef REP_G1
#define REP_G1 1
#endif
#ifndef REP_G2
#define REP_G2 1
#endif
#ifndef REP_PRO
#define REP_PRO 1
#endif
#ifndef REP_THIN
#define REP_THIN 1
#endif
    float* XR = (float*)(ws + WS_XR); const float* MOD = (const float*)(ws + WS_MOD);
    bf16_t* H = (bf16_t*)(ws + WS_H); bf16_t* BIG = (bf16_t*)(ws + WS_BIG);
    const int cu = (int)blockIdx.x;

    if (IN(PH_PRO)) { phase_prologue(F, args); if (REP_PRO == 2) { VM_WAIT(); __syncthreads(); phase_prologue(F, args); } SEAM(PH_PRO); }

#define KS_OUT 8
#define KS_FOUT 16
    float* PEND = (float*)(ws + WS_F1);
#define RESID_GEMM(Aptr, Btptr, KK, LD, GATE, KS, SKIPC) do { \
        { pg8::Gemm g{Aptr, Btptr, LD, LD, KK}; pg8::Sched2D S{32, D / 256, F.G, cu, LD, LD, 1}; pg8::EpiResid E{XR, GATE}; pg8::gemm_phase<pg8::EpiResid, pg8::Sched2D, true>(F.lds, g, S, E); } \
        if (!(SKIPC)) { pg8::Gemm g{Aptr, Btptr, LD, LD, (KK) / (KS)}; pg8::SchedCtxSplit S{D / 256, KS, F.G, (F.G - 1 - cu), LD, LD, (KK) / (KS)}; pg8::EpiPartial E{PEND}; pg8::gemm_phase<pg8::EpiPartial, pg8::SchedCtxSplit, true>(F.lds, g, S, E); } } while (0)
#define FFN_PHASES(l, P_FMOD, P_FIN, P_FOUT, SKIPC) \
    if (IN(P_FMOD)) { const float* mod = MOD + (size_t)(l) * 3 * NMOD; phase_modulate(F, XR, args.in[7] + (l) * D, mod + 3 * D, mod + 4 * D, H, SKIPC, (SKIPC) ? nullptr : PEND, KS_OUT, mod + 2 * D); if (REP_THIN == 2) { VM_WAIT(); __syncthreads(); phase_modulate(F, XR, args.in[7] + (l) * D, mod + 3 * D, mod + 4 * D, H, SKIPC); } SEAM(P_FMOD); } \
    if (IN(P_FIN)) { pg8::Gemm g{H, (const bf16_t*)(ws + WS_WIN_T) + (size_t)(l) * DFF * D, D, D, D}; pg8::Sched2D S{(SKIPC) ? 32 : 34, DFF / 256, F.G, cu, D, D, SKIPC, REP_FIN}; \
        pg8::EpiBf16<2> E{BIG, LDH, 1.f}; pg8::gemm_phase<pg8::EpiBf16<2>, pg8::Sched2D, true>(F.lds, g, S, E); SEAM(P_FIN); } \
    if (IN(P_FOUT)) { const float* mod = MOD + (size_t)(l) * 3 * NMOD; RESID_GEMM(BIG, (const bf16_t*)(ws + WS_WOUT_T) + (size_t)(l) * LDH * D, DFF, LDH, mod + 5 * D, KS_FOUT, SKIPC); SEAM(P_FOUT); }

    bf16_t* A2 = (bf16_t*)(ws + WS_A2);
    if (IN(L0_MOD)) { phase_modulate(F, XR, args.in[6] + 0 * D, MOD + 0 * D, MOD + 1 * D, H, false); SEAM(L0_MOD); }
    if (IN(L0_CH)) { pg8::Gemm g{(const bf16_t*)(ws + WS_TC), H, 512, D, 512}; pg8::SchedChan S{F.G, cu}; pg8::EpiChan E{BIG, BIG + (size_t)2 * 2048 * LDH};
        pg8::gemm_phase<pg8::EpiChan, pg8::SchedChan, true>(F.lds, g, S, E); SEAM(L0_CH); }
    if (IN(L0_POS)) {
        { pg8::Gemm g{(const bf16_t*)(ws + WS_PT), BIG, LDH, LDH, 8192}; pg8::SchedPosL S{F.G, cu, REP_POS}; pg8::EpiBf16<0> E{A2, D, 0.00069053396600248786f};
          pg8::gemm_phase<pg8::EpiBf16<0>, pg8::SchedPosL, true>(F.lds, g, S, E); }
        { pg8::Gemm g{(const bf16_t*)(ws + WS_PC), BIG + (size_t)2 * 2048 * LDH, 512, 512, 512}; pg8::SchedPosC S{F.G, cu}; pg8::EpiBf16<0> E{A2, D, 0.0027621358640099515f};
          pg8::gemm_phase<pg8::EpiBf16<0>, pg8::SchedPosC, true>(F.lds, g, S, E); }
        SEAM(L0_POS); }
    if (IN(L0_OUT)) { RESID_GEMM(A2, (const bf16_t*)(ws + WS_FNO_T), D, D, MOD + 2 * D, KS_OUT, 0); SEAM(L0_OUT); }
    FFN_PHASES(0, L0_FMOD, L0_FIN, L0_FOUT, 0)

    if (IN(L1_MOD)) { const float* mod = MOD + (size_t)1 * 3 * NMOD; phase_modulate(F, XR, args.in[6] + 1 * D, mod + 0 * D, mod + 1 * D, H, false, PEND, KS_FOUT, MOD + (size_t)0 * 3 * NMOD + 5 * D); SEAM(L1_MOD); }
    if (IN(L1_IN)) { pg8::Gemm g{H, (const bf16_t*)(ws + WS_GMIN_T), D, D, D}; pg8::Sched2D S{34, 16, F.G, cu, D, D, 0, REP_MIXIN}; pg8::EpiGeluStats<true> E{BIG, 4096, (float*)(ws + WS_LNS)};
        pg8::gemm_phase<pg8::EpiGeluStats<true>, pg8::Sched2D, true>(F.lds, g, S, E); SEAM(L1_IN); }
    if (IN(L1_SP)) { phase_spatial(F, BIG, (const float*)(ws + WS_LNS), args.in[13], args.in[14], (const bf16_t*)(ws + WS_GMWS), args.in[16], A2); if (REP_THIN == 2) phase_spatial(F, BIG, (const float*)(ws + WS_LNS), args.in[13], args.in[14], (const bf16_t*)(ws + WS_GMWS), args.in[16], A2); SEAM(L1_SP); }
    if (IN(L1_OUT)) { const float* mod = MOD + (size_t)1 * 3 * NMOD; RESID_GEMM(A2, (const bf16_t*)(ws + WS_GMOUT_T), D, D, mod + 2 * D, KS_OUT, 0); SEAM(L1_OUT); }
    FFN_PHASES(1, L1_FMOD, L1_FIN, L1_FOUT, 0)

    float* F1 = (float*)(ws + WS_F1); float* F2 = (float*)(ws + WS_F2);
    if (IN(L2_MOD)) { const float* mod = MOD + (size_t)2 * 3 * NMOD; phase_modulate(F, XR, args.in[6] + 2 * D, mod + 0 * D, mod + 1 * D, H, false, PEND, KS_FOUT, MOD + (size_t)1 * 3 * NMOD + 5 * D); SEAM(L2_MOD); }
    if (IN(L2_QKV)) { pg8::Gemm g{H, (const bf16_t*)(ws + WS_DFIN_T), D, D, D}; pg8::Sched2D S{34, 24, F.G, cu, D, D, 0, REP_MIXIN}; pg8::EpiQKV E{BIG, (const float*)(ws + WS_ROPE)};
        pg8::gemm_phase<pg8::EpiQKV, pg8::Sched2D, true>(F.lds, g, S, E); SEAM(L2_QKV); }
    if (IN(L2_ATT)) { phase_attention2(F, BIG, args.in[19], args.in[20], A2, REP_ATT); SEAM(L2_ATT); }
    if (IN(L2_OUT)) { const float* mod = MOD + (size_t)2 * 3 * NMOD; RESID_GEMM(A2, (const bf16_t*)(ws + WS_DFOUT_T), D, D, mod + 2 * D, KS_OUT, 0); SEAM(L2_OUT); }
    FFN_PHASES(2, L2_FMOD, L2_FIN, L2_FOUT, 0)

    if (IN(L3_MOD)) { const float* mod = MOD + (size_t)3 * 3 * NMOD; phase_modulate(F, XR, args.in[6] + 3 * D, mod + 0 * D, mod + 1 * D, H, false, PEND, KS_FOUT, MOD + (size_t)2 * 3 * NMOD + 5 * D); SEAM(L3_MOD); }
    if (IN(L3_IN)) { pg8::Gemm g{H, (const bf16_t*)(ws + WS_GLIN_T), D, D, D}; pg8::Sched2D S{34, 25, F.G, cu, D, D, 0, REP_MIXIN}; pg8::EpiGla E{BIG, (float*)(ws + G_GD)};
        pg8::gemm_phase<pg8::EpiGla, pg8::Sched2D, true>(F.lds, g, S, E); SEAM(L3_IN); }
    if (IN(L3_G1)) { phase_gla_pre(F, BIG, (const float*)(ws + G_GD), args.in[23], args.in[24], ws, REP_G1); SEAM(L3_G1); }
    if (IN(L3_G2)) { phase_gla_scan(F, ws, F1, F2, REP_G2); SEAM(L3_G2); }
    if (IN(L3_FSH)) { phase_gla_finish(F, F1, F2, BIG, args.in[25], A2); if (REP_THIN == 2) phase_gla_finish(F, F1, F2, BIG, args.in[25], A2); SEAM(L3_FSH); }
    if (IN(L3_OUT)) { const float* mod = MOD + (size_t)3 * 3 * NMOD; pg8::Gemm g{A2, (const bf16_t*)(ws + WS_GLOUT_T), D, D, D}; pg8::Sched2D S{32, D / 256, F.G, cu, D, D, 1}; pg8::EpiResid E{XR, mod + 2 * D};
        pg8::gemm_phase<pg8::EpiResid, pg8::Sched2D, true>(F.lds, g, S, E); SEAM(L3_OUT); }
    FFN_PHASES(3, L3_FMOD, L3_FIN, L3_FOUT, 1)

    if (IN(PH_FINAL)) { phase_final(F, XR, args.in[10], args.out); }
#undef IN
#undef SEAM
}
#ifndef MK_ONE_LAUNCH
#define MK_ONE_LAUNCH 1
#endif
extern "C" void kernel_launch(void* const* d_in, const int* in_sizes, int n_in, void* d_out, int out_size, void* d_ws, size_t ws_size, hipStream_t st) {
    static int grid = 0;
    if (grid == 0) {
        int dev = 0, cus = 0;
        if (hipGetDevice(&dev) != hipSuccess || hipDeviceGetAttribute(&cus, hipDeviceAttributeMultiprocessorCount, dev) != hipSuccess) { fprintf(stderr, "device query failed\n"); grid = -1; return; }
        if (hipFuncSetAttribute((const void*)mk_fwd, hipFuncAttributeMaxDynamicSharedMemorySize, LDS_BYTES) != hipSuccess) { fprintf(stderr, "hipFuncSetAttribute failed\n"); grid = -1; return; }
        if (WS_END_MK > ws_size) { fprintf(stderr, "ws too small: need %zu have %zu\n", (size_t)WS_END_MK, ws_size); grid = -1; return; }
        grid = cus;
    }
    if (grid < 0) return;
    unsigned char* wsb = (unsigned char*)d_ws;
    (void)hipMemsetAsync(wsb + WS_CTL, 0, CTL_ZERO_BYTES, st);
    Args a{};
    for (int i = 0; i < 27; ++i) a.in[i] = (const float*)d_in[i];
    a.out = (float*)d_out; a.ws = wsb;
    if (MK_ONE_LAUNCH) { a.ph_lo = 0; a.ph_hi = NPH; a.li = 0; hipLaunchKernelGGL(mk_fwd, dim3(grid), dim3(NWAVES * 64), LDS_BYTES, st, a); }
    else for (int p = 0; p < NPH; ++p) { a.ph_lo = p; a.ph_hi = p + 1; a.li = p; hipLaunchKernelGGL(mk_fwd, dim3(grid), dim3(NWAVES * 64), LDS_BYTES, st, a); }
}
```

Measured before the change: 4.956 ms.

## Defer weight transposes into idle tails of later phases and retune attention PV

The prologue now transposes only the first layer's FFN weights. The remaining FFN-in, FFN-out and gMLP-out transposes are spread into the tail of earlier GEMM phases, run by CUs that are idle after the static tile schedule, so they overlap with compute instead of blocking the prologue. The transpose tiles widen from 64x32 to 64x64 with f32x4 loads. The attention PV loop is rewritten to software-pipeline the LDS transposed reads across the d-blocks with partial lgkmcnt waits. The attention unit also gains a comp==0 branch. There are smaller changes too: a fresh_tid helper to rematerialise thread IDs and cut register pressure, a readfirstlane on lambda, and a rep=2 masked-residual mode. The deferred transposes must finish before their consumer phase, which depends on the barrier seams, and the work is split across CUs using hard-coded offsets that assume 256 CUs.

```diff
diff --git a/kernel.hip b/kernel.hip
--- a/kernel.hip
+++ b/kernel.hip
@@ -23,6 +23,7 @@
 #define LDS_WAIT() asm volatile("s_waitcnt lgkmcnt(0)" ::: "memory")
 #define VM_WAIT() asm volatile("s_waitcnt vmcnt(0)" ::: "memory")
 
+__device__ __forceinline__ int fresh_tid() { int t = threadIdx.x; asm volatile("" : "+v"(t)); return t; }
 __device__ __forceinline__ int mrow_of_tile(int pm) { const int b = pm >= 17 ? 1 : 0; const int t = pm - 17 * b; return t == 16 ? 2 : b; }
 
 namespace pg8 {
@@ -45,13 +46,13 @@
     __device__ __forceinline__ bool next(int i, Unit& u) const {
         int pm, pn; if (!static_tile(rep == 2 ? (i >> 1) : i, G, c, nM, nN, pm, pn)) return false;
         if (skip_ctx) pm += (pm >= 16) ? 1 : 0;
-        u.pm = pm; u.pn = pn; u.z = 0; u.aoff = (size_t)pm * BM * lda * 2; u.boff = (size_t)pn * BM * ldb * 2; return true;
+        u.pm = pm; u.pn = pn; u.z = (rep == 2) ? (i & 1) : 0; u.aoff = (size_t)pm * BM * lda * 2; u.boff = (size_t)pn * BM * ldb * 2; return true;
     }
 };
 
 template <class Epi, class Sched, bool ALIGN_EPI>
 __device__ __forceinline__ void gemm_phase(LAS unsigned char* lds, const Gemm g, const Sched& S, const Epi& E) {
-    const int tid = threadIdx.x, wid = __builtin_amdgcn_readfirstlane(tid >> 6), lane = tid & 63, wr = wid >> 2, wc = wid & 3, fr = lane & 15, fq = lane >> 4;
+    const int tid = fresh_tid(), wid = __builtin_amdgcn_readfirstlane(tid >> 6), lane = tid & 63, wr = wid >> 2, wc = wid & 3, fr = lane & 15, fq = lane >> 4;
     const int nt = g.K / BK;
     unsigned voffA[2], voffB[2];
 #pragma unroll
@@ -168,7 +169,7 @@
     float* X; const float* gate;
     __device__ __forceinline__ void operator()(const f32x4 (&acc)[2][2][4][2], const Unit& u, int wr, int wc, int fr, int fq) const {
         const int row0 = u.pm * BM + wr * 64 + fr, col0 = u.pn * BM + wc * 32 + 4 * fq;
-        const float* gp = gate + (size_t)mrow_of_tile(u.pm) * NMOD + col0;
+        const float* gp = gate + (size_t)mrow_of_tile(u.pm) * NMOD + col0; const float msk = u.z ? 0.f : 1.f;
         f32x4 gv[2][2];
 #pragma unroll
         for (int bj = 0; bj < 2; ++bj)
@@ -181,7 +182,7 @@
 #pragma unroll
                 for (int bj = 0; bj < 2; ++bj)
 #pragma unroll
-                    for (int n = 0; n < 2; ++n) { f32x4* p = (f32x4*)(rowp + bj * HALF + n * 16); *p = *p + gv[bj][n] * acc[ai][bj][m][n]; } }
+                    for (int n = 0; n < 2; ++n) { f32x4* p = (f32x4*)(rowp + bj * HALF + n * 16); *p = *p + gv[bj][n] * acc[ai][bj][m][n] * msk; } }
     }
 };
 
@@ -432,30 +433,43 @@
 
 template <int MAP>
 __device__ __forceinline__ void transpose_item(const float* W, int K, int N, bf16_t* WT, int ldt, LAS float* scr, int item, int lane) {
-    const int nblk = N / 32, kb = item / nblk, nb = item % nblk, k0 = 64 * kb, n0 = 32 * nb;
+    const int nblk = (N + 63) / 64, kb = item / nblk, nb = item % nblk, k0 = 64 * kb, n0 = 64 * nb;
+    const int c4 = (lane & 15) * 4; const bool cok = n0 + c4 < N;
 #pragma unroll 8
-    for (int i = 0; i < 32; ++i) { const int kk = 2 * i + (lane >> 5); scr[kk * 33 + (lane & 31)] = W[(size_t)(k0 + kk) * N + n0 + (lane & 31)]; }
+    for (int i = 0; i < 16; ++i) { const int kk = 4 * i + (lane >> 4); f32x4 v = {0.f, 0.f, 0.f, 0.f}; if (cok) v = *(const f32x4*)(W + (size_t)(k0 + kk) * N + n0 + c4);
+        LAS float* d = scr + kk * 65 + c4; d[0] = v.x; d[1] = v.y; d[2] = v.z; d[3] = v.w; }
     LDS_WAIT(); asm volatile("" ::: "memory");
     const int c = lane & 7;
 #pragma unroll
-    for (int j = 0; j < 4; ++j) { const int n = (lane >> 3) + 8 * j; const LAS float* s = scr + (8 * c) * 33 + n;
-        u32x4 o; o.x = pk2(s[0 * 33], s[1 * 33]); o.y = pk2(s[2 * 33], s[3 * 33]); o.z = pk2(s[4 * 33], s[5 * 33]); o.w = pk2(s[6 * 33], s[7 * 33]);
+    for (int j = 0; j < 8; ++j) { const int n = (lane >> 3) + 8 * j; const LAS float* s = scr + (8 * c) * 65 + n;
+        u32x4 o; o.x = pk2(s[0 * 65], s[1 * 65]); o.y = pk2(s[2 * 65], s[3 * 65]); o.z = pk2(s[4 * 65], s[5 * 65]); o.w = pk2(s[6 * 65], s[7 * 65]);
         int nn = n0 + n;
-        if (MAP == 1) { if (nn < 4096) { const int blk = nn >> 7, w = nn & 127, sgn = w >> 6, i2 = w & 63; nn = blk * 128 + 2 * i2 + sgn; } }
-        *(u32x4*)(WT + (size_t)nn * ldt + k0 + 8 * c) = o; }
+        if (nn < N) {
+            if (MAP == 1) { if (nn < 4096) { const int blk = nn >> 7, w = nn & 127, sgn = w >> 6, i2 = w & 63; nn = blk * 128 + 2 * i2 + sgn; } }
+            *(u32x4*)(WT + (size_t)nn * ldt + k0 + 8 * c) = o; } }
     LDS_WAIT(); asm volatile("" ::: "memory");
 }
 template <int MAP>
 __device__ __forceinline__ void transpose_all(Frame& F, const float* W, int K, int N, bf16_t* WT, int ldt = 0) {
+    const int f_tid = fresh_tid(), f_lane = f_tid & 63, f_wave = __builtin_amdgcn_readfirstlane(f_tid >> 6); (void)f_lane; (void)f_wave;
     if (ldt == 0) ldt = K;
-    LAS float* scr = (LAS float*)(F.lds + F.wave * 16384);
-    const int gw = F.vcu * NWAVES + F.wave, NGW = F.G * NWAVES, nitems = (K / 64) * (N / 32);
-    for (int it = gw; it < nitems; it += NGW) transpose_item<MAP>(W, K, N, WT, ldt, scr, it, F.lane);
+    LAS float* scr = (LAS float*)(F.lds + f_wave * 16896);
+    const int gw = F.vcu * NWAVES + f_wave, NGW = F.G * NWAVES, nitems = (K / 64) * ((N + 63) / 64);
+    for (int it = gw; it < nitems; it += NGW) transpose_item<MAP>(W, K, N, WT, ldt, scr, it, f_lane);
+}
+
+template <int MAP = 0>
+__device__ __forceinline__ void transpose_part(Frame& F, const float* W, int K, int N, bf16_t* WT, int ldt, int part, int nparts) {
+    const int f_tid = fresh_tid(), f_lane = f_tid & 63, f_wave = __builtin_amdgcn_readfirstlane(f_tid >> 6);
+    LAS float* scr = (LAS float*)(F.lds + f_wave * 16896);
+    const int nitems = (K / 64) * ((N + 63) / 64);
+    for (int it = part * NWAVES + f_wave; it < nitems; it += nparts * NWAVES) transpose_item<MAP>(W, K, N, WT, ldt, scr, it, f_lane);
 }
 
 __device__ __forceinline__ void phase_prologue(Frame& F, const Args& a) {
+    const int f_tid = fresh_tid(), f_lane = f_tid & 63, f_wave = __builtin_amdgcn_readfirstlane(f_tid >> 6); (void)f_lane; (void)f_wave;
     unsigned char* ws = a.ws;
-    const int gw = F.vcu * NWAVES + F.wave, NGW = F.G * NWAVES, lane = F.lane;
+    const int gw = F.vcu * NWAVES + f_wave, NGW = F.G * NWAVES, lane = f_lane;
     {
         float* XR = (float*)(ws + WS_XR);
         for (int row = gw; row < M; row += NGW) {
@@ -469,7 +483,7 @@
     if (F.vcu < 192) {
         float* MOD = (float*)(ws + WS_MOD);
         const float* c = a.in[1]; const float* cc = a.in[3]; const float* wa = a.in[4]; const float* ba = a.in[5];
-        const int l = F.vcu / 48, jg = F.vcu % 48, col = jg * 256 + 4 * lane, w = F.wave;
+        const int l = F.vcu / 48, jg = F.vcu % 48, col = jg * 256 + 4 * lane, w = f_wave;
         const float* wp = wa + ((size_t)l * D + w * 256) * NMOD + col;
         f32x4 a0 = {0.f, 0.f, 0.f, 0.f}, a1 = a0, a2 = a0;
 #pragma unroll 8
@@ -483,19 +497,16 @@
         LAS float* part = (LAS float*)F.lds;
         *(LAS f32x4*)(part + (w * 3 + 0) * 256 + 4 * lane) = a0; *(LAS f32x4*)(part + (w * 3 + 1) * 256 + 4 * lane) = a1; *(LAS f32x4*)(part + (w * 3 + 2) * 256 + 4 * lane) = a2;
         __syncthreads();
-        for (int i = F.tid; i < 768; i += NWAVES * 64) { const int r = i >> 8, cj = i & 255; float sacc = ba[(size_t)l * NMOD + jg * 256 + cj];
+        for (int i = f_tid; i < 768; i += NWAVES * 64) { const int r = i >> 8, cj = i & 255; float sacc = ba[(size_t)l * NMOD + jg * 256 + cj];
 #pragma unroll
             for (int ww = 0; ww < 8; ++ww) sacc += part[(ww * 3 + r) * 256 + cj];
             MOD[((size_t)l * 3 + r) * NMOD + jg * 256 + cj] = sacc; }
         __syncthreads();
     }
-    for (int l = 0; l < 4; ++l) {
-        transpose_all<0>(F, a.in[8] + (size_t)l * D * DFF, D, DFF, (bf16_t*)(ws + WS_WIN_T) + (size_t)l * DFF * D);
-        transpose_all<0>(F, a.in[9] + (size_t)l * DFF * D, DFF, D, (bf16_t*)(ws + WS_WOUT_T) + (size_t)l * LDH * D, LDH);
-    }
+    transpose_all<0>(F, a.in[8], D, DFF, (bf16_t*)(ws + WS_WIN_T));
+    transpose_all<0>(F, a.in[9], DFF, D, (bf16_t*)(ws + WS_WOUT_T), LDH);
     transpose_all<0>(F, a.in[11], D, D, (bf16_t*)(ws + WS_FNO_T));
     transpose_all<0>(F, a.in[12], D, 4096, (bf16_t*)(ws + WS_GMIN_T));
-    transpose_all<0>(F, a.in[17], D, D, (bf16_t*)(ws + WS_GMOUT_T));
     transpose_all<1>(F, a.in[18], D, 6144, (bf16_t*)(ws + WS_DFIN_T));
     transpose_all<0>(F, a.in[21], D, D, (bf16_t*)(ws + WS_DFOUT_T));
     transpose_all<0>(F, a.in[22], D, 6176, (bf16_t*)(ws + WS_GLIN_T));
@@ -541,7 +552,8 @@
 }
 
 __device__ __forceinline__ void phase_modulate(Frame& F, float* X, const float* g, const float* shift, const float* scale, bf16_t* H, bool skip_ctx, const float* pend = nullptr, int pend_ks = 0, const float* pgate = nullptr) {
-    const int gw = F.vcu * NWAVES + F.wave, NGW = F.G * NWAVES, lane = F.lane;
+    const int f_tid = fresh_tid(), f_lane = f_tid & 63, f_wave = __builtin_amdgcn_readfirstlane(f_tid >> 6); (void)f_lane; (void)f_wave;
+    const int gw = F.vcu * NWAVES + f_wave, NGW = F.G * NWAVES, lane = f_lane;
     for (int row = gw; row < M; row += NGW) {
         const int mr = mrow_of_tile(row >> 8);
         if (skip_ctx && mr == 2) continue;
@@ -572,7 +584,8 @@
     }
 }
 __device__ __forceinline__ void phase_final(Frame& F, const float* X, const float* g, float* out) {
-    const int gw = F.vcu * NWAVES + F.wave, NGW = F.G * NWAVES, lane = F.lane;
+    const int f_tid = fresh_tid(), f_lane = f_tid & 63, f_wave = __builtin_amdgcn_readfirstlane(f_tid >> 6); (void)f_lane; (void)f_wave;
+    const int gw = F.vcu * NWAVES + f_wave, NGW = F.G * NWAVES, lane = f_lane;
     for (int orow = gw; orow < BATCH * SEQ; orow += NGW) {
         const int b = orow >> 12, t = orow & 4095;
         const f32x4* xr = (const f32x4*)(X + (size_t)(b * RB + t) * D) + lane;
@@ -587,8 +600,9 @@
 }
 
 __device__ __forceinline__ void phase_spatial(Frame& F, const bf16_t* Z, const float* LNS, const float* ln_g, const float* ln_b, const bf16_t* WsB, const float* b_s, bf16_t* OUT) {
+    const int f_tid = fresh_tid(), f_lane = f_tid & 63, f_wave = __builtin_amdgcn_readfirstlane(f_tid >> 6); (void)f_lane; (void)f_wave;
     LAS bf16_t* VT = (LAS bf16_t*)(F.lds); LAS float* S = (LAS float*)(F.lds + 36864); LAS float* ST = (LAS float*)(F.lds + 104448);
-    const int tid = F.tid, lane = F.lane, w = F.wave, l32 = lane & 31, hi = lane >> 5;
+    const int tid = f_tid, lane = f_lane, w = f_wave, l32 = lane & 31, hi = lane >> 5;
     for (int unit = F.vcu; unit < 68 * 16; unit += F.G) {
         const int chunk = unit >> 4, h = unit & 15; const int row0 = chunk * 128;
         if (tid < 128) { float sm = 0.f, sq = 0.f; const f32x2* pp = (const f32x2*)(LNS + (size_t)(row0 + tid) * 64);
@@ -634,7 +648,8 @@
 }
 
 __device__ __forceinline__ void phase_lnstats(Frame& F, const bf16_t* Z, float* LNS) {
-    const int gw = F.vcu * NWAVES + F.wave, NGW = F.G * NWAVES, lane = F.lane;
+    const int f_tid = fresh_tid(), f_lane = f_tid & 63, f_wave = __builtin_amdgcn_readfirstlane(f_tid >> 6); (void)f_lane; (void)f_wave;
+    const int gw = F.vcu * NWAVES + f_wave, NGW = F.G * NWAVES, lane = f_lane;
     for (int row = gw; row < M; row += NGW) {
         const u32x4* zr = (const u32x4*)(Z + (size_t)row * 4096 + 2048) + lane; float s = 0.f, q = 0.f;
 #pragma unroll
@@ -657,34 +672,46 @@
 template <int OFF> __device__ __forceinline__ s16x4 tr_read(int vb) {
   s16x4 r; asm volatile("ds_read_b64_tr_b16 %0, %1 offset:%2" : "=&v"(r) : "v"(vb), "i"(OFF) : "memory"); return r;
 }
-template <int D0, int HF> __device__ __forceinline__ void pv_half(f32x16& od, int vb, bf16x8 paA, bf16x8 paB) {
-  const s16x4 l0 = tr_read<v_rd_off(D0, 2 * HF, 0)>(vb), h0 = tr_read<v_rd_off(D0, 2 * HF, 1)>(vb), l1 = tr_read<v_rd_off(D0, 2 * HF + 1, 0)>(vb), h1 = tr_read<v_rd_off(D0, 2 * HF + 1, 1)>(vb);
-  asm volatile("s_waitcnt lgkmcnt(0)" ::: "memory"); SBAR();
-#define PK(L, H) (bf16x8){L[0], L[1], L[2], L[3], H[0], H[1], H[2], H[3]}
-  od = __builtin_amdgcn_mfma_f32_32x32x16_bf16(paA, PK(l0, h0), od, 0, 0, 0);
-  od = __builtin_amdgcn_mfma_f32_32x32x16_bf16(paB, PK(l1, h1), od, 0, 0, 0);
-#undef PK
-}
+#define TRD(D0, HF, A0, A1, A2, A3) do { A0 = tr_read<v_rd_off(D0, 2 * HF, 0)>(vb); A1 = tr_read<v_rd_off(D0, 2 * HF, 1)>(vb); A2 = tr_read<v_rd_off(D0, 2 * HF + 1, 0)>(vb); A3 = tr_read<v_rd_off(D0, 2 * HF + 1, 1)>(vb); } while (0)
+#define PVM(OD, A0, A1, A2, A3) do { OD = __builtin_amdgcn_mfma_f32_32x32x16_bf16(paA, (bf16x8){A0[0], A0[1], A0[2], A0[3], A1[0], A1[1], A1[2], A1[3]}, OD, 0, 0, 0); \
+    OD = __builtin_amdgcn_mfma_f32_32x32x16_bf16(paB, (bf16x8){A2[0], A2[1], A2[2], A2[3], A3[0], A3[1], A3[2], A3[3]}, OD, 0, 0, 0); } while (0)
+#define LW(n) do { asm volatile("s_waitcnt lgkmcnt(" #n ")" ::: "memory"); SBAR(); } while (0)
+template <int HF> __device__ __forceinline__ void pv_all(f32x16* o, int vb, bf16x8 paA, bf16x8 paB) {
+  s16x4 a0, a1, a2, a3, b0, b1, b2, b3;
+  TRD(0, HF, a0, a1, a2, a3); TRD(1, HF, b0, b1, b2, b3); LW(4); PVM(o[0], a0, a1, a2, a3); SBAR();
+  TRD(2, HF, a0, a1, a2, a3); LW(4); PVM(o[1], b0, b1, b2, b3); SBAR();
+  TRD(3, HF, b0, b1, b2, b3); LW(4); PVM(o[2], a0, a1, a2, a3); SBAR();
+  TRD(4, HF, a0, a1, a2, a3); LW(4); PVM(o[3], b0, b1, b2, b3); SBAR();
+  TRD(5, HF, b0, b1, b2, b3); LW(4); PVM(o[4], a0, a1, a2, a3); SBAR();
+  TRD(6, HF, a0, a1, a2, a3); LW(4); PVM(o[5], b0, b1, b2, b3); SBAR();
+  TRD(7, HF, b0, b1, b2, b3); LW(4); PVM(o[6], a0, a1, a2, a3); SBAR();
+  LW(0); PVM(o[7], b0, b1, b2, b3); SBAR();
+}
+#undef TRD
+#undef PVM
+#undef LW
 __device__ __forceinline__ void unit(const bf16* __restrict__ Qb, const bf16* __restrict__ Kb, const bf16* __restrict__ Vb, bf16* __restrict__ Ob, int seq, float lam, const float* __restrict__ gsub, LAS unsigned char* lds) {
-  const int tid = threadIdx.x, wid = __builtin_amdgcn_readfirstlane(tid >> 6), lane = tid & 63, r32 = lane & 31, hi = lane >> 5, comp = wid >> 2, wq = wid & 3;
+  const int tid = fresh_tid(), wid = __builtin_amdgcn_readfirstlane(tid >> 6), lane = tid & 63, r32 = lane & 31, hi = lane >> 5, comp = wid >> 2, wq = wid & 3;
+  lam = __int_as_float(__builtin_amdgcn_readfirstlane(__float_as_int(lam)));
   LAS float* wsf = (LAS float*)(lds + 131072) + wid * 64;
   float m_reg = -1e30f, l_reg = 0.f; f32x16 o[8] = {}; bf16x8 qr[8];
   { const bf16* Qw = Qb + (long)(wq * 32 + r32) * 6144 + comp * 128 + hi * 8;
 #pragma unroll
     for (int d0 = 0; d0 < 8; ++d0) qr[d0] = *reinterpret_cast<const bf16x8*>(Qw + d0 * 16); }
   const int mat = wid >> 1; const bf16* sbase = (mat < 2) ? Kb + mat * 128 : Vb + (mat - 2) * 128;
-  unsigned s0; int dodd;
-  if (mat < 2) { const int ce = ((lane & 15) ^ (lane >> 4)) * 8; s0 = (unsigned)(((wid & 1) * 32 + (lane >> 4)) * 6144 + ce); dodd = (ce & 32) ? -32 : 32; }
-  else { s0 = (unsigned)(((wid & 1) * 32 + ((lane >> 4) & 1) * 8 + ((lane >> 2) & 3)) * 6144 + (lane >> 5) * 32 + (lane & 3) * 8); dodd = 64; }
   const int rstep1 = (mat < 2) ? 4 * 6144 : 0, rstepV2 = (mat < 2) ? 0 : 4 * 6144, rstepV4 = (mat < 2) ? 0 : 16 * 6144;
 #define SOFF(i) (s0 + (unsigned)((i) * rstep1 + (((i) >> 1) & 1) * rstepV2 + (((i) >> 2) & 1) * rstepV4 + ((i) & 1) * dodd))
-#define ISSUE(t, buf) do { const bf16* _s = sbase + (long)(t) * 64 * 6144; _Pragma("unroll") for (int _i = 0; _i < 8; ++_i) \
+#define ISSUE(t, buf) do { const int ln_ = fresh_tid() & 63; unsigned s0; int dodd;     \
+    if (mat < 2) { const int ce = ((ln_ & 15) ^ (ln_ >> 4)) * 8; s0 = (unsigned)(((wid & 1) * 32 + (ln_ >> 4)) * 6144 + ce); dodd = (ce & 32) ? -32 : 32; } \
+    else { s0 = (unsigned)(((wid & 1) * 32 + ((ln_ >> 4) & 1) * 8 + ((ln_ >> 2) & 3)) * 6144 + (ln_ >> 5) * 32 + (ln_ & 3) * 8); dodd = 64; } \
+    const bf16* _s = sbase + (long)(t) * 64 * 6144; _Pragma("unroll") for (int _i = 0; _i < 8; ++_i) \
     __builtin_amdgcn_global_load_lds((const unsigned*)(_s + SOFF(_i)), (LAS unsigned*)(lds + (buf) * 65536 + wid * 8192 + _i * 1024), 16, 0, 0); } while (0)
   int kbase[4];
 #pragma unroll
   for (int q = 0; q < 4; ++q) kbase[q] = r32 * 256 + ((q * 32 + hi * 16) ^ ((r32 & 7) << 4));
   const int NT = seq >> 6;
   ISSUE(0, 0); asm volatile("s_waitcnt vmcnt(0)" ::: "memory"); __syncthreads();
+  if (comp == 0) {
   for (int j = 0; j < NT; ++j) {
     const int buf = j & 1;
     if (j + 1 < NT) ISSUE(j + 1, buf ^ 1);
@@ -720,12 +747,53 @@
         for (int d = 0; d < 8; ++d)
 #pragma unroll
           for (int r = 0; r < 16; ++r) o[d][r] *= wsf[crow(r, hi)]; }
-      if (hf == 0) { pv_half<0, 0>(o[0], vb, paA, paB); pv_half<1, 0>(o[1], vb, paA, paB); pv_half<2, 0>(o[2], vb, paA, paB); pv_half<3, 0>(o[3], vb, paA, paB);
-                     pv_half<4, 0>(o[4], vb, paA, paB); pv_half<5, 0>(o[5], vb, paA, paB); pv_half<6, 0>(o[6], vb, paA, paB); pv_half<7, 0>(o[7], vb, paA, paB); }
-      else         { pv_half<0, 1>(o[0], vb, paA, paB); pv_half<1, 1>(o[1], vb, paA, paB); pv_half<2, 1>(o[2], vb, paA, paB); pv_half<3, 1>(o[3], vb, paA, paB);
-                     pv_half<4, 1>(o[4], vb, paA, paB); pv_half<5, 1>(o[5], vb, paA, paB); pv_half<6, 1>(o[6], vb, paA, paB); pv_half<7, 1>(o[7], vb, paA, paB); }
+      if (hf == 0) pv_all<0>(o, vb, paA, paB); else pv_all<1>(o, vb, paA, paB);
     }
     asm volatile("s_waitcnt vmcnt(0)" ::: "memory"); __syncthreads();
+  }
+  } else {
+  for (int j = 0; j < NT; ++j) {
+    const int buf = j & 1;
+    if (j + 1 < NT) ISSUE(j + 1, buf ^ 1);
+    const LAS unsigned char* Ks = lds + buf * 65536 + comp * 16384;
+    const int vb = (int)(uintptr_t)(lds + buf * 65536 + 32768) + v_rd_base(lane);
+    {
+      f32x16 p0 = {}, p1 = {};
+#pragma unroll
+      for (int d0 = 0; d0 < 8; ++d0) { const bf16x8 b0 = *reinterpret_cast<const LAS bf16x8*>(Ks + kbase[d0 & 3] + (d0 >> 2) * 128), b1 = *reinterpret_cast<const LAS bf16x8*>(Ks + kbase[d0 & 3] + (d0 >> 2) * 128 + 8192);
+        p0 = __builtin_amdgcn_mfma_f32_32x32x16_bf16(b0, qr[d0], p0, 0, 0, 0); p1 = __builtin_amdgcn_mfma_f32_32x32x16_bf16(b1, qr[d0], p1, 0, 0, 0); }
+      float pmax = p0[0];
+#pragma unroll
+      for (int r = 1; r < 16; ++r) pmax = fmaxf(pmax, p0[r]);
+#pragma unroll
+      for (int r = 0; r < 16; ++r) pmax = fmaxf(pmax, p1[r]);
+      { auto rr = __builtin_amdgcn_permlane32_swap(__float_as_uint(pmax), __float_as_uint(pmax), false, false); pmax = fmaxf(__uint_as_float(rr[0]), __uint_as_float(rr[1])); }
+      float mn, alpha;
+      if (__builtin_expect(__all(pmax - m_reg <= THR2), 1)) { mn = m_reg; alpha = 1.f; }
+      else { mn = fmaxf(m_reg, pmax); alpha = __builtin_amdgcn_exp2f(m_reg - mn); m_reg = mn; }
+#define PK4(P, BASE, OUT) do { unsigned a0 = cvtpk(P[BASE + 0], P[BASE + 1]), a1 = cvtpk(P[BASE + 2], P[BASE + 3]);   \
+      unsigned b0_ = cvtpk(P[BASE + 4], P[BASE + 5]), b1_ = cvtpk(P[BASE + 6], P[BASE + 7]);                              \
+      auto r0 = __builtin_amdgcn_permlane32_swap(a0, b0_, false, false); auto r1 = __builtin_amdgcn_permlane32_swap(a1, b1_, false, false); \
+      u32x4 w_ = {r0[0], r1[0], r0[1], r1[1]}; OUT = *reinterpret_cast<bf16x8*>(&w_); } while (0)
+      float ps = 0.f; bf16x8 pa0, pa1, pa2, pa3;
+#pragma unroll
+      for (int r = 0; r < 16; ++r) { p0[r] = __builtin_amdgcn_exp2f(p0[r] - mn); ps += p0[r]; }
+      PK4(p0, 0, pa0); PK4(p0, 8, pa1); SBAR();
+#pragma unroll
+      for (int r = 0; r < 16; ++r) { p1[r] = __builtin_amdgcn_exp2f(p1[r] - mn); ps += p1[r]; }
+      PK4(p1, 0, pa2); PK4(p1, 8, pa3);
+      { auto rr = __builtin_amdgcn_permlane32_swap(__float_as_uint(ps), __float_as_uint(ps), false, false); ps = __uint_as_float(rr[0]) + __uint_as_float(rr[1]); }
+      l_reg = l_reg * alpha + ps;
+#undef PK4
+      if (__any(alpha < 1.f)) { if (hi == 0) wsf[r32] = alpha; asm volatile("s_waitcnt lgkmcnt(0)" ::: "memory");
+#pragma unroll
+        for (int d = 0; d < 8; ++d)
+#pragma unroll
+          for (int r = 0; r < 16; ++r) o[d][r] *= wsf[crow(r, hi)]; }
+      pv_all<0>(o, vb, pa0, pa1); pv_all<1>(o, vb, pa2, pa3);
+    }
+    asm volatile("s_waitcnt vmcnt(0)" ::: "memory"); __syncthreads();
+  }
   }
 #undef ISSUE
 #undef SOFF
@@ -762,7 +830,7 @@
 }
 
 __device__ __forceinline__ void phase_attention2(Frame& F, const bf16_t* QKV, const float* lamv, const float* gsub, bf16_t* OUT, int rep = 1) {
-    const int lane = F.lane;
+    const int lane = fresh_tid() & 63;
     const float d0 = wave_sum(lamv[lane] * lamv[128 + lane] + lamv[64 + lane] * lamv[192 + lane]);
     const float d1 = wave_sum(lamv[256 + lane] * lamv[384 + lane] + lamv[320 + lane] * lamv[448 + lane]);
     const float lam = expf(d0) - expf(d1) + 0.47071301834358414f;
@@ -775,35 +843,40 @@
 }
 constexpr size_t G_QD = WS_G1, G_KT = WS_G1 + 34 * MiB, G_VT = WS_G1 + 68 * MiB, G_ATT = WS_G1 + 102 * MiB, G_DEC = WS_G1 + 111 * MiB, G_GD = WS_G1 + 113 * MiB;
 __device__ __forceinline__ void phase_gla_pre(Frame& F, const bf16_t* P, const float* GD, const float* wup, const float* bgate, unsigned char* ws, int rep = 1) {
-    LAS bf16_t* QDs = (LAS bf16_t*)(F.lds); LAS bf16_t* KIs = (LAS bf16_t*)(F.lds + 33792); LAS float* gds = (LAS float*)(F.lds + 67584); LAS float* tot = (LAS float*)(F.lds + 71680);
+    const int f_tid = fresh_tid(), f_lane = f_tid & 63, f_wave = __builtin_amdgcn_readfirstlane(f_tid >> 6); (void)f_lane; (void)f_wave;
+    LAS bf16_t* QDs = (LAS bf16_t*)(F.lds); LAS bf16_t* KIs = (LAS bf16_t*)(F.lds + 33792); LAS float* gds = (LAS float*)(F.lds + 67584); LAS float* tot = (LAS float*)(F.lds + 71680); LAS bf16_t* VS = (LAS bf16_t*)(F.lds + 73728);
     bf16_t* QD = (bf16_t*)(ws + G_QD); bf16_t* KT = (bf16_t*)(ws + G_KT); bf16_t* VT = (bf16_t*)(ws + G_VT); bf16_t* ATT = (bf16_t*)(ws + G_ATT); float* DEC = (float*)(ws + G_DEC);
-    const int tid = F.tid, lane = F.lane, w = F.wave, d = tid & 255, th = tid >> 8;
+    const int tid = f_tid, lane = f_lane, w = f_wave, d = tid & 255, th = tid >> 8;
     for (int it = 0;; ++it) { const int unit = (it / rep) * F.G + F.vcu; if (unit >= 1088) break;
         const int dir = unit & 1, h = (unit >> 1) & 3, uidx = unit >> 3; const int b = uidx >= 68 ? 1 : 0, c = uidx - 68 * b; const bool isctx = c >= 64;
         const size_t row0 = (size_t)b * RB + (size_t)c * 64;
         { const int t = tid >> 3, r2 = (tid & 7) * 2; const f32x2 gv = *(const f32x2*)(GD + (row0 + t) * 32 + dir * 16 + r2); gds[t * 16 + r2] = gv.x; gds[t * 16 + r2 + 1] = gv.y; }
+#pragma unroll
+        for (int i = 0; i < 4; ++i) { const int idx = tid + 512 * i, t = idx >> 5, c8 = (idx & 31) * 8; const bf16_t* src = P + (row0 + t) * 6400 + h * 256 + c8;
+            *(LAS u32x4*)(QDs + t * 264 + c8) = *(const u32x4*)src; *(LAS u32x4*)(KIs + t * 264 + c8) = *(const u32x4*)(src + 1024); }
+        if (dir == 0) {
+#pragma unroll
+            for (int i = 0; i < 8; ++i) { const int idx = tid + 512 * i, sx = idx >> 6, c8 = (idx & 63) * 8; *(LAS u32x4*)(VS + sx * 520 + c8) = *(const u32x4*)(P + (row0 + sx) * 6400 + 2048 + h * 512 + c8); }
+        }
         float wu[16];
 #pragma unroll
         for (int r = 0; r < 16; ++r) wu[r] = wup[(size_t)(dir * 16 + r) * 1024 + h * 256 + d];
         const float bgv = bgate[dir * 1024 + h * 256 + d];
+        __syncthreads();
         if (dir == 0) {
-            u32x4 pk[8];
-#pragma unroll
-            for (int s8 = 0; s8 < 8; ++s8) { unsigned short e[8];
-#pragma unroll
-                for (int j = 0; j < 8; ++j) e[j] = P[(row0 + s8 * 8 + j) * 6400 + 2048 + h * 512 + tid];
-                pk[s8] = (u32x4){(unsigned)e[0] | ((unsigned)e[1] << 16), (unsigned)e[2] | ((unsigned)e[3] << 16), (unsigned)e[4] | ((unsigned)e[5] << 16), (unsigned)e[6] | ((unsigned)e[7] << 16)}; }
             u32x4* dst = (u32x4*)(VT + ((size_t)uidx * 2048 + h * 512 + tid) * 64);
 #pragma unroll
-            for (int s8 = 0; s8 < 8; ++s8) dst[s8] = pk[s8];
-        }
-        __syncthreads();
+            for (int s8 = 0; s8 < 8; ++s8) { unsigned e[8];
+#pragma unroll
+                for (int j = 0; j < 8; ++j) e[j] = VS[(s8 * 8 + j) * 520 + tid];
+                dst[s8] = (u32x4){e[0] | (e[1] << 16), e[2] | (e[3] << 16), e[4] | (e[5] << 16), e[6] | (e[7] << 16)}; }
+        }
         float bc[32]; float run = 0.f;
 #pragma unroll
         for (int i = 0; i < 32; ++i) { const int t = th * 32 + i; float z = bgv;
 #pragma unroll
             for (int r = 0; r < 16; ++r) z = fmaf(gds[t * 16 + r], wu[r], z);
-            bc[i] = (fminf(z, 0.f) - log1pf(__expf(-fabsf(z)))) * 0.0625f; }
+            bc[i] = (fminf(z, 0.f) - __logf(1.f + __expf(-fabsf(z)))) * 0.0625f; }
         if (dir == 0) {
 #pragma unroll
             for (int i = 0; i < 32; ++i) { run += bc[i]; bc[i] = run; }
@@ -821,11 +894,9 @@
             float kt2[2];
 #pragma unroll
             for (int e = 0; e < 2; ++e) { const int t = th * 32 + i + e; const float bcum = bc[i + e] + addv;
-                const float qv = bf2f(P[(row0 + t) * 6400 + h * 256 + d]), kv = bf2f(P[(row0 + t) * 6400 + 1024 + h * 256 + d]);
+                const float qv = bf2f(QDs[t * 264 + d]), kv = bf2f(KIs[t * 264 + d]);
                 const float ex = __expf(bcum); const float qd = qv * 0.0625f * ex, ki = kv * __expf(-bcum); kt2[e] = kv * __expf(blast - bcum);
-                const bf16_t qb = (bf16_t)f2bf(qd);
-                QDs[t * 264 + d] = qb; KIs[t * 264 + d] = (bf16_t)f2bf(ki);
-                if (!isctx) QD[((size_t)dir * M + row0 + t) * 1024 + h * 256 + d] = qb; }
+                QDs[t * 264 + d] = (bf16_t)f2bf(qd); KIs[t * 264 + d] = (bf16_t)f2bf(ki); }
             ktp[i >> 1] = cvt_pk_bf16(kt2[0], kt2[1]);
         }
         { u32x4* dst = (u32x4*)(KT + ((((size_t)dir * 136 + uidx) * 4 + h) * 256 + d) * 64 + th * 32);
@@ -834,6 +905,11 @@
         if (th == 0) DEC[(((size_t)dir * 136 + uidx) * 4 + h) * 256 + d] = __expf(blast);
         __syncthreads();
         if (!isctx) {
+#pragma unroll
+            for (int i = 0; i < 4; ++i) { const int idx = tid + 512 * i, t = idx >> 5, c8 = (idx & 31) * 8;
+                *(u32x4*)(QD + ((size_t)dir * M + row0 + t) * 1024 + h * 256 + c8) = *(const LAS u32x4*)(QDs + t * 264 + c8); }
+        }
+        if (!isctx) {
             const int fr = lane & 15, fq = lane >> 4;
 #pragma unroll
             for (int tl = 0; tl < 2; ++tl) { const int tile = 2 * w + tl, ti = tile >> 2, si = tile & 3; f32x4 acc = {0.f, 0.f, 0.f, 0.f};
@@ -849,10 +925,11 @@
     }
 }
 __device__ __forceinline__ void phase_gla_scan(Frame& F, unsigned char* ws, float* O0, float* O1, int rep = 1) {
+    const int f_tid = fresh_tid(), f_lane = f_tid & 63, f_wave = __builtin_amdgcn_readfirstlane(f_tid >> 6); (void)f_lane; (void)f_wave;
     LAS bf16_t* QDs = (LAS bf16_t*)(F.lds); LAS bf16_t* KTs = (LAS bf16_t*)(F.lds + 33792); LAS bf16_t* VTs = (LAS bf16_t*)(F.lds + 70656); LAS bf16_t* ATs = (LAS bf16_t*)(F.lds + 75264);
     LAS float* DECs = (LAS float*)(F.lds + 84480); LAS float* PART = (LAS float*)(F.lds + 85504);
     const bf16_t* QD = (const bf16_t*)(ws + G_QD); const bf16_t* KT = (const bf16_t*)(ws + G_KT); const bf16_t* VT = (const bf16_t*)(ws + G_VT); const bf16_t* ATT = (const bf16_t*)(ws + G_ATT); const float* DEC = (const float*)(ws + G_DEC);
-    const int tid = F.tid, lane = F.lane, w = F.wave, l32 = lane & 31, hi = lane >> 5;
+    const int tid = f_tid, lane = f_lane, w = f_wave, l32 = lane & 31, hi = lane >> 5;
     for (int it = 0;; ++it) { const int L = (it / rep) * F.G + (int)blockIdx.x; if (L >= 256) break;
         const int slice = L & 15, combo = L >> 4, dir = combo & 1, h = (combo >> 1) & 3, b = combo >> 3;
         float* Od = dir ? O1 : O0;
@@ -917,7 +994,8 @@
     }
 }
 __device__ __forceinline__ void phase_gla_finish(Frame& F, const float* O0, const float* O1, const bf16_t* P, const float* g, bf16_t* OUT) {
-    const int gw = F.vcu * NWAVES + F.wave, NGW = F.G * NWAVES, lane = F.lane;
+    const int f_tid = fresh_tid(), f_lane = f_tid & 63, f_wave = __builtin_amdgcn_readfirstlane(f_tid >> 6); (void)f_lane; (void)f_wave;
+    const int gw = F.vcu * NWAVES + f_wave, NGW = F.G * NWAVES, lane = f_lane;
     const f32x4 ga = *(const f32x4*)(g + 8 * lane), gb = *(const f32x4*)(g + 8 * lane + 4);
     for (int lr = gw; lr < BATCH * SEQ; lr += NGW) {
         const size_t row = (size_t)(lr >> 12) * RB + (lr & 4095);
@@ -958,6 +1036,12 @@
 #define REP_BAR 1
 #endif
 #define SEAM(k) do { if (IN(k) && IN((k) + 1)) { xcd_barrier(bar); if (REP_BAR == 2) xcd_barrier(bar); } } while (0)
+#ifndef REP_FOUT
+#define REP_FOUT 1
+#endif
+#ifndef REP_OUT
+#define REP_OUT 1
+#endif
 #ifndef REP_POS
 #define REP_POS 1
 #endif
@@ -988,22 +1072,27 @@
 
     if (IN(PH_PRO)) { phase_prologue(F, args); if (REP_PRO == 2) { VM_WAIT(); __syncthreads(); phase_prologue(F, args); } SEAM(PH_PRO); }
 
+#define BG_WIN(l, part, nparts)  transpose_part(F, args.in[8] + (size_t)(l) * D * DFF, D, DFF, (bf16_t*)(ws + WS_WIN_T) + (size_t)(l) * DFF * D, D, part, nparts)
+#define BG_WOUT(l, part, nparts) transpose_part(F, args.in[9] + (size_t)(l) * DFF * D, DFF, D, (bf16_t*)(ws + WS_WOUT_T) + (size_t)(l) * LDH * D, LDH, part, nparts)
 #define KS_OUT 8
 #define KS_FOUT 16
     float* PEND = (float*)(ws + WS_F1);
 #define RESID_GEMM(Aptr, Btptr, KK, LD, GATE, KS, SKIPC) do { \
-        { pg8::Gemm g{Aptr, Btptr, LD, LD, KK}; pg8::Sched2D S{32, D / 256, F.G, cu, LD, LD, 1}; pg8::EpiResid E{XR, GATE}; pg8::gemm_phase<pg8::EpiResid, pg8::Sched2D, true>(F.lds, g, S, E); } \
+        { pg8::Gemm g{Aptr, Btptr, LD, LD, KK}; pg8::Sched2D S{32, D / 256, F.G, cu, LD, LD, 1, ((KK) == DFF) ? REP_FOUT : REP_OUT}; pg8::EpiResid E{XR, GATE}; pg8::gemm_phase<pg8::EpiResid, pg8::Sched2D, true>(F.lds, g, S, E); } \
         if (!(SKIPC)) { pg8::Gemm g{Aptr, Btptr, LD, LD, (KK) / (KS)}; pg8::SchedCtxSplit S{D / 256, KS, F.G, (F.G - 1 - cu), LD, LD, (KK) / (KS)}; pg8::EpiPartial E{PEND}; pg8::gemm_phase<pg8::EpiPartial, pg8::SchedCtxSplit, true>(F.lds, g, S, E); } } while (0)
 #define FFN_PHASES(l, P_FMOD, P_FIN, P_FOUT, SKIPC) \
     if (IN(P_FMOD)) { const float* mod = MOD + (size_t)(l) * 3 * NMOD; phase_modulate(F, XR, args.in[7] + (l) * D, mod + 3 * D, mod + 4 * D, H, SKIPC, (SKIPC) ? nullptr : PEND, KS_OUT, mod + 2 * D); if (REP_THIN == 2) { VM_WAIT(); __syncthreads(); phase_modulate(F, XR, args.in[7] + (l) * D, mod + 3 * D, mod + 4 * D, H, SKIPC); } SEAM(P_FMOD); } \
     if (IN(P_FIN)) { pg8::Gemm g{H, (const bf16_t*)(ws + WS_WIN_T) + (size_t)(l) * DFF * D, D, D, D}; pg8::Sched2D S{(SKIPC) ? 32 : 34, DFF / 256, F.G, cu, D, D, SKIPC, REP_FIN}; \
-        pg8::EpiBf16<2> E{BIG, LDH, 1.f}; pg8::gemm_phase<pg8::EpiBf16<2>, pg8::Sched2D, true>(F.lds, g, S, E); SEAM(P_FIN); } \
+        pg8::EpiBf16<2> E{BIG, LDH, 1.f}; pg8::gemm_phase<pg8::EpiBf16<2>, pg8::Sched2D, true>(F.lds, g, S, E); \
+        if (!(SKIPC)) { const int part_ = F.G == 256 ? cu - 64 : cu, np_ = F.G == 256 ? 192 : F.G; if (part_ >= 0) { BG_WIN((l) + 1, part_, np_); \
+            } } SEAM(P_FIN); } \
     if (IN(P_FOUT)) { const float* mod = MOD + (size_t)(l) * 3 * NMOD; RESID_GEMM(BIG, (const bf16_t*)(ws + WS_WOUT_T) + (size_t)(l) * LDH * D, DFF, LDH, mod + 5 * D, KS_FOUT, SKIPC); SEAM(P_FOUT); }
 
     bf16_t* A2 = (bf16_t*)(ws + WS_A2);
     if (IN(L0_MOD)) { phase_modulate(F, XR, args.in[6] + 0 * D, MOD + 0 * D, MOD + 1 * D, H, false); SEAM(L0_MOD); }
     if (IN(L0_CH)) { pg8::Gemm g{(const bf16_t*)(ws + WS_TC), H, 512, D, 512}; pg8::SchedChan S{F.G, cu}; pg8::EpiChan E{BIG, BIG + (size_t)2 * 2048 * LDH};
-        pg8::gemm_phase<pg8::EpiChan, pg8::SchedChan, true>(F.lds, g, S, E); SEAM(L0_CH); }
+        pg8::gemm_phase<pg8::EpiChan, pg8::SchedChan, true>(F.lds, g, S, E);
+        if (F.G == 256 && cu >= 32) transpose_part(F, args.in[17], D, D, (bf16_t*)(ws + WS_GMOUT_T), D, cu - 32, 224); else if (F.G != 256) transpose_part(F, args.in[17], D, D, (bf16_t*)(ws + WS_GMOUT_T), D, cu, F.G); SEAM(L0_CH); }
     if (IN(L0_POS)) {
         { pg8::Gemm g{(const bf16_t*)(ws + WS_PT), BIG, LDH, LDH, 8192}; pg8::SchedPosL S{F.G, cu, REP_POS}; pg8::EpiBf16<0> E{A2, D, 0.00069053396600248786f};
           pg8::gemm_phase<pg8::EpiBf16<0>, pg8::SchedPosL, true>(F.lds, g, S, E); }
@@ -1015,7 +1104,8 @@
 
     if (IN(L1_MOD)) { const float* mod = MOD + (size_t)1 * 3 * NMOD; phase_modulate(F, XR, args.in[6] + 1 * D, mod + 0 * D, mod + 1 * D, H, false, PEND, KS_FOUT, MOD + (size_t)0 * 3 * NMOD + 5 * D); SEAM(L1_MOD); }
     if (IN(L1_IN)) { pg8::Gemm g{H, (const bf16_t*)(ws + WS_GMIN_T), D, D, D}; pg8::Sched2D S{34, 16, F.G, cu, D, D, 0, REP_MIXIN}; pg8::EpiGeluStats<true> E{BIG, 4096, (float*)(ws + WS_LNS)};
-        pg8::gemm_phase<pg8::EpiGeluStats<true>, pg8::Sched2D, true>(F.lds, g, S, E); SEAM(L1_IN); }
+        pg8::gemm_phase<pg8::EpiGeluStats<true>, pg8::Sched2D, true>(F.lds, g, S, E);
+        { const int part_ = F.G == 256 ? cu - 32 : cu, np_ = F.G == 256 ? 224 : F.G; if (part_ >= 0) { BG_WOUT(1, part_, np_); } } SEAM(L1_IN); }
     if (IN(L1_SP)) { phase_spatial(F, BIG, (const float*)(ws + WS_LNS), args.in[13], args.in[14], (const bf16_t*)(ws + WS_GMWS), args.in[16], A2); if (REP_THIN == 2) phase_spatial(F, BIG, (const float*)(ws + WS_LNS), args.in[13], args.in[14], (const bf16_t*)(ws + WS_GMWS), args.in[16], A2); SEAM(L1_SP); }
     if (IN(L1_OUT)) { const float* mod = MOD + (size_t)1 * 3 * NMOD; RESID_GEMM(A2, (const bf16_t*)(ws + WS_GMOUT_T), D, D, mod + 2 * D, KS_OUT, 0); SEAM(L1_OUT); }
     FFN_PHASES(1, L1_FMOD, L1_FIN, L1_FOUT, 0)
@@ -1023,14 +1113,16 @@
     float* F1 = (float*)(ws + WS_F1); float* F2 = (float*)(ws + WS_F2);
     if (IN(L2_MOD)) { const float* mod = MOD + (size_t)2 * 3 * NMOD; phase_modulate(F, XR, args.in[6] + 2 * D, mod + 0 * D, mod + 1 * D, H, false, PEND, KS_FOUT, MOD + (size_t)1 * 3 * NMOD + 5 * D); SEAM(L2_MOD); }
     if (IN(L2_QKV)) { pg8::Gemm g{H, (const bf16_t*)(ws + WS_DFIN_T), D, D, D}; pg8::Sched2D S{34, 24, F.G, cu, D, D, 0, REP_MIXIN}; pg8::EpiQKV E{BIG, (const float*)(ws + WS_ROPE)};
-        pg8::gemm_phase<pg8::EpiQKV, pg8::Sched2D, true>(F.lds, g, S, E); SEAM(L2_QKV); }
+        pg8::gemm_phase<pg8::EpiQKV, pg8::Sched2D, true>(F.lds, g, S, E);
+        { const int part_ = F.G == 256 ? cu - 48 : cu, np_ = F.G == 256 ? 208 : F.G; if (part_ >= 0) { BG_WOUT(2, part_, np_); } } SEAM(L2_QKV); }
     if (IN(L2_ATT)) { phase_attention2(F, BIG, args.in[19], args.in[20], A2, REP_ATT); SEAM(L2_ATT); }
     if (IN(L2_OUT)) { const float* mod = MOD + (size_t)2 * 3 * NMOD; RESID_GEMM(A2, (const bf16_t*)(ws + WS_DFOUT_T), D, D, mod + 2 * D, KS_OUT, 0); SEAM(L2_OUT); }
     FFN_PHASES(2, L2_FMOD, L2_FIN, L2_FOUT, 0)
 
     if (IN(L3_MOD)) { const float* mod = MOD + (size_t)3 * 3 * NMOD; phase_modulate(F, XR, args.in[6] + 3 * D, mod + 0 * D, mod + 1 * D, H, false, PEND, KS_FOUT, MOD + (size_t)2 * 3 * NMOD + 5 * D); SEAM(L3_MOD); }
     if (IN(L3_IN)) { pg8::Gemm g{H, (const bf16_t*)(ws + WS_GLIN_T), D, D, D}; pg8::Sched2D S{34, 25, F.G, cu, D, D, 0, REP_MIXIN}; pg8::EpiGla E{BIG, (float*)(ws + G_GD)};
-        pg8::gemm_phase<pg8::EpiGla, pg8::Sched2D, true>(F.lds, g, S, E); SEAM(L3_IN); }
+        pg8::gemm_phase<pg8::EpiGla, pg8::Sched2D, true>(F.lds, g, S, E);
+        if (F.G == 256 && cu >= 82) BG_WOUT(3, cu - 82, 174); else if (F.G != 256) BG_WOUT(3, cu, F.G); SEAM(L3_IN); }
     if (IN(L3_G1)) { phase_gla_pre(F, BIG, (const float*)(ws + G_GD), args.in[23], args.in[24], ws, REP_G1); SEAM(L3_G1); }
     if (IN(L3_G2)) { phase_gla_scan(F, ws, F1, F2, REP_G2); SEAM(L3_G2); }
     if (IN(L3_FSH)) { phase_gla_finish(F, F1, F2, BIG, args.in[25], A2); if (REP_THIN == 2) phase_gla_finish(F, F1, F2, BIG, args.in[25], A2); SEAM(L3_FSH); }
```

New measurement: 4.815 ms. 1.03x faster.
